# Kernel tuning notes

Measured on AMD Instinct MI355X. Metric: run time of the kernel, lower is better.

Reference implementation:

```python
"""Hybrid diffusion / flow-matching backbone: one inference step through DEPTH shared-weight layers.

Each layer, on both sub-layers: sandwich RMSNorm (pre and post) plus adaLN shift/scale/gate from SiLU(cond).
  token-mixing sub-layer: one combined input projection whose columns feed three parallel branches
    A  bidirectional S5 (complex diagonal SSM, ZOH, associative scan, Re(C h) + D u, GLU)
    B  bidirectional chunked GLA (low-rank data-dependent key-dim decay, per-head RMSNorm, swish output gate)
    C  windowed GQA (+-128 tokens, banded blocks) with a learned per-head sink logit, 2-D axial rotary on latents
  plus the per-branch merge gates; each branch is projected to D_MODEL, merged by per-channel sigmoid gates,
  then one output projection.
  channel-mixing sub-layer: SwiGLU FFN.
Context tokens (modulated by c_ctx) read only context; latent tokens (modulated by c) read the cached
context tensors plus all latent tokens.

Inputs
  x_prompt  (BATCH, SEQ, D_MODEL)            context tokens of new requests
  x_sample  (DEC_BATCH, DEC_SEQ, D_MODEL)    noisy latent tokens, grid rows = DEC_SEQ // GRID_W
  cache_k, cache_v (DEC_BATCH, DEPTH, PAST_LEN, ATT_KV_HEADS, HEAD_DIM)   context keys / values (no rotary)
  state_s5  (DEC_BATCH, DEPTH, 2, S5_GROUPS, S5_STATE, 2)   final context S5 state [direction, group, state, re/im]
  state_gla (DEC_BATCH, DEPTH, 2, GLA_HEADS, GLA_DK, GLA_DV) final context GLA state [direction, head, dk, dv]
  c (DEC_BATCH, D_MODEL) latent conditioning, c_ctx (D_MODEL,) learned context conditioning
Output tuple
  y_prompt      (BATCH, SEQ, D_MODEL)
  y_sample      (DEC_BATCH, DEC_SEQ, D_MODEL)
  new_cache_k   (BATCH, DEPTH, SEQ, ATT_KV_HEADS, HEAD_DIM)
  new_cache_v   (BATCH, DEPTH, SEQ, ATT_KV_HEADS, HEAD_DIM)
  new_state_s5  (BATCH, DEPTH, 2, S5_GROUPS, S5_STATE, 2)
  new_state_gla (BATCH, DEPTH, 2, GLA_HEADS, GLA_DK, GLA_DV)
"""
import math
import jax, jax.numpy as jnp
from jax import lax
import numpy as np

D_MODEL = 1024
BATCH = 16
SEQ = 256
DEPTH = 2
DEC_BATCH = 8
DEC_SEQ = 1024
PAST_LEN = 256

GRID_W = 64
ROPE_BASE = 10000.0
S5_WIDTH = 512
S5_GROUP = 16
S5_GROUPS = S5_WIDTH // S5_GROUP
S5_STATE = 64
GLA_HEADS = 4
GLA_DK = 64
GLA_DV = 128
GLA_QK = GLA_HEADS * GLA_DK
GLA_V = GLA_HEADS * GLA_DV
GLA_RANK = 16
GLA_NORMALIZER = 16.0
GLA_CHUNK = 32
ATT_HEADS = 8
ATT_KV_HEADS = 2
HEAD_DIM = 64
Q_PER_KV = ATT_HEADS // ATT_KV_HEADS
ATT_Q = ATT_HEADS * HEAD_DIM
ATT_KV = ATT_KV_HEADS * HEAD_DIM
WINDOW = 128
ATT_BLOCK = 128
N_BRANCH = 3
BRANCH_W = 512
IN_SIZES = (S5_WIDTH, GLA_QK, GLA_QK, GLA_V, GLA_V, GLA_RANK, GLA_RANK, ATT_Q, ATT_KV, ATT_KV, N_BRANCH * D_MODEL)
D_IN = sum(IN_SIZES)
FFN_HIDDEN = -(-8 * D_MODEL // (3 * 256)) * 256
RMS_EPS = 1e-6


def rmsnorm(x, g):
    xf = x.astype(jnp.float32)
    y = xf * lax.rsqrt(jnp.mean(xf * xf, axis=-1, keepdims=True) + RMS_EPS)
    return (y * g.astype(jnp.float32)).astype(x.dtype)


def axial_rope(x):
    L = x.shape[1]
    rows = L // GRID_W
    row = jnp.repeat(jnp.arange(rows, dtype=jnp.float32), GRID_W)
    col = jnp.tile(jnp.arange(GRID_W, dtype=jnp.float32), rows)
    half = HEAD_DIM // 2
    quarter = half // 2
    inv = ROPE_BASE ** (-jnp.arange(quarter, dtype=jnp.float32) / quarter)

    def rot(xa, pos):
        ang = pos[:, None] * inv[None, :]
        cos = jnp.cos(ang)[None, :, None, :]
        sin = jnp.sin(ang)[None, :, None, :]
        x1, x2 = xa[..., :quarter], xa[..., quarter:]
        return jnp.concatenate([x1 * cos - x2 * sin, x1 * sin + x2 * cos], axis=-1)

    return jnp.concatenate([rot(x[..., :half], row), rot(x[..., half:], col)], axis=-1)


def s5_discretize(lam_re, lam_im, log_step, b_re, b_im):
    lam_re = lam_re.astype(jnp.float32)
    lam_im = lam_im.astype(jnp.float32)
    dt = jnp.exp(log_step.astype(jnp.float32))
    mag = jnp.exp(lam_re * dt)
    ar = mag * jnp.cos(lam_im * dt)
    ai = mag * jnp.sin(lam_im * dt)
    nr, ni = ar - 1.0, ai
    den = lam_re * lam_re + lam_im * lam_im
    fr = (nr * lam_re + ni * lam_im) / den
    fi = (ni * lam_re - nr * lam_im) / den
    b_re = b_re.astype(jnp.float32)
    b_im = b_im.astype(jnp.float32)
    br = fr[..., None] * b_re - fi[..., None] * b_im
    bi = fr[..., None] * b_im + fi[..., None] * b_re
    return ar, ai, br, bi


def s5_scan(u, ar, ai, br, bi, h0_re, h0_im):
    bu_re = jnp.einsum('blgs,gps->blgp', u, br)
    bu_im = jnp.einsum('blgs,gps->blgp', u, bi)
    bu_re = bu_re.at[:, 0].add(ar * h0_re - ai * h0_im)
    bu_im = bu_im.at[:, 0].add(ar * h0_im + ai * h0_re)
    a_re = jnp.broadcast_to(ar, bu_re.shape)
    a_im = jnp.broadcast_to(ai, bu_im.shape)

    def combine(e1, e2):
        a1r, a1i, b1r, b1i = e1
        a2r, a2i, b2r, b2i = e2
        return (a1r * a2r - a1i * a2i, a1r * a2i + a1i * a2r,
                a2r * b1r - a2i * b1i + b2r, a2r * b1i + a2i * b1r + b2i)

    _, _, hr, hi = lax.associative_scan(combine, (a_re, a_im, bu_re, bu_im), axis=1)
    return hr, hi


def s5_branch(u_flat, h0, lp, want_state):
    B_, L, _ = u_flat.shape
    u = u_flat.astype(jnp.float32).reshape(B_, L, S5_GROUPS, S5_GROUP)
    h0 = h0.astype(jnp.float32)
    y = u * lp['s5_d'].astype(jnp.float32).reshape(S5_GROUPS, S5_GROUP)
    finals = []
    for d in range(2):
        ud = u if d == 0 else u[:, ::-1]
        ar, ai, br, bi = s5_discretize(lp['s5_lam_re'][d], lp['s5_lam_im'][d], lp['s5_log_step'][d],
                                       lp['s5_b_re'][d], lp['s5_b_im'][d])
        hr, hi = s5_scan(ud, ar, ai, br, bi, h0[:, d, :, :, 0], h0[:, d, :, :, 1])
        yd = (jnp.einsum('blgp,gsp->blgs', hr, lp['s5_c_re'][d].astype(jnp.float32))
              - jnp.einsum('blgp,gsp->blgs', hi, lp['s5_c_im'][d].astype(jnp.float32)))
        y = y + (yd if d == 0 else yd[:, ::-1])
        if want_state:
            finals.append(jnp.stack([hr[:, -1], hi[:, -1]], axis=-1))
    y = jax.nn.gelu(y.reshape(B_, L, S5_WIDTH))
    a, g = jnp.split(y @ lp['w_glu'].astype(jnp.float32), 2, axis=-1)
    out = (a * jax.nn.sigmoid(g)).astype(u_flat.dtype)
    fin = jnp.stack(finals, axis=1) if want_state else None
    return out, fin


def gla_chunked(q, k, v, gk, s0):
    B_, L, H, _ = q.shape
    n = L // GLA_CHUNK

    def chunk(t):
        return t.reshape(B_, n, GLA_CHUNK, H, t.shape[-1]).transpose(1, 0, 3, 2, 4)

    qc, kc, vc, gc = chunk(q), chunk(k), chunk(v), chunk(gk)
    bcum = jnp.cumsum(gc, axis=3)
    mask = jnp.tril(jnp.ones((GLA_CHUNK, GLA_CHUNK), dtype=bool))
    diff = bcum[..., :, None, :] - bcum[..., None, :, :]
    decay = jnp.exp(jnp.where(mask[:, :, None], diff, -jnp.inf))
    att = jnp.einsum('nbhid,nbhjd,nbhijd->nbhij', qc, kc, decay)
    o_intra = jnp.einsum('nbhij,nbhjv->nbhiv', att, vc)
    blast = bcum[..., -1:, :]
    q_in = qc * jnp.exp(bcum)
    k_out = kc * jnp.exp(blast - bcum)
    d_last = jnp.exp(blast[..., 0, :])

    def step(s, inp):
        qi, ko, vi, dl = inp
        o = jnp.einsum('bhcd,bhdv->bhcv', qi, s)
        s = s * dl[..., None] + jnp.einsum('bhcd,bhcv->bhdv', ko, vi)
        return s, o

    s_fin, o_inter = lax.scan(step, s0, (q_in, k_out, vc, d_last))
    o = (o_intra + o_inter).transpose(1, 0, 3, 2, 4).reshape(B_, L, H, v.shape[-1])
    return o, s_fin


def gla_branch(q_b, k_b, v_b, g_b, lr_f, lr_b, s0, lp, want_state):
    B_, L, _ = q_b.shape
    q = q_b.astype(jnp.float32).reshape(B_, L, GLA_HEADS, GLA_DK) * (GLA_DK ** -0.5)
    k = k_b.astype(jnp.float32).reshape(B_, L, GLA_HEADS, GLA_DK)
    v = v_b.astype(jnp.float32).reshape(B_, L, GLA_HEADS, GLA_DV)
    s0 = s0.astype(jnp.float32)
    o = None
    finals = []
    for d, lr in enumerate((lr_f, lr_b)):
        gk = jax.nn.log_sigmoid(lr.astype(jnp.float32) @ lp['gla_w_gk'][d].astype(jnp.float32)
                                + lp['gla_b_gk'][d].astype(jnp.float32)) / GLA_NORMALIZER
        gk = gk.reshape(B_, L, GLA_HEADS, GLA_DK)
        if d == 0:
            od, sd = gla_chunked(q, k, v, gk, s0[:, 0])
        else:
            od, sd = gla_chunked(q[:, ::-1], k[:, ::-1], v[:, ::-1], gk[:, ::-1], s0[:, 1])
            od = od[:, ::-1]
        o = od if o is None else o + od
        if want_state:
            finals.append(sd)
    o = rmsnorm(o, lp['gla_norm_g']).reshape(B_, L, GLA_V) * jax.nn.silu(g_b.astype(jnp.float32))
    fin = jnp.stack(finals, axis=1) if want_state else None
    return o.astype(q_b.dtype), fin


def context_attention(q, k, v, sink):
    B_, L = q.shape[:2]
    nb = L // ATT_BLOCK
    scale = HEAD_DIM ** -0.5
    qb = q.reshape(B_, nb, ATT_BLOCK, ATT_KV_HEADS, Q_PER_KV, HEAD_DIM).transpose(1, 0, 2, 3, 4, 5)
    sk = sink.astype(jnp.float32).reshape(ATT_KV_HEADS, Q_PER_KV)[None, :, :, None, None]

    def block(qblk):
        s = jnp.einsum('bqkgd,bskd->bkgqs', qblk, k) * scale
        m = jnp.maximum(jnp.max(s, axis=-1, keepdims=True), sk)
        p = jnp.exp(s - m)
        den = jnp.sum(p, axis=-1, keepdims=True) + jnp.exp(sk - m)
        o = jnp.einsum('bkgqs,bskd->bqkgd', p / den, v)
        return o

    o = lax.map(block, qb)
    return o.transpose(1, 0, 2, 3, 4, 5).reshape(B_, L, ATT_Q)


def latent_attention(q, k, v, ck, cv, sink):
    B_, L = q.shape[:2]
    nb = L // ATT_BLOCK
    scale = HEAD_DIM ** -0.5
    qb = q.reshape(B_, nb, ATT_BLOCK, ATT_KV_HEADS, Q_PER_KV, HEAD_DIM)

    def band(t):
        tb = t.reshape(B_, nb, ATT_BLOCK, ATT_KV_HEADS, HEAD_DIM)
        pad = jnp.pad(tb, ((0, 0), (1, 1), (0, 0), (0, 0), (0, 0)))
        return jnp.concatenate([pad[:, :-2], pad[:, 1:-1], pad[:, 2:]], axis=2)

    kw, vw = band(k), band(v)
    qpos = jnp.arange(ATT_BLOCK)[:, None]
    kpos = jnp.arange(3 * ATT_BLOCK)[None, :] - ATT_BLOCK
    abs_k = jnp.arange(nb)[:, None, None] * ATT_BLOCK + kpos[None]
    valid = (jnp.abs(kpos - qpos)[None] <= WINDOW) & (abs_k >= 0) & (abs_k < L)
    s_w = jnp.einsum('bnqkgd,bnskd->bnkgqs', qb, kw) * scale
    s_w = jnp.where(valid[None, :, None, None], s_w, -jnp.inf)
    s_c = jnp.einsum('bnqkgd,bskd->bnkgqs', qb, ck) * scale
    sk = sink.astype(jnp.float32).reshape(ATT_KV_HEADS, Q_PER_KV)[None, None, :, :, None, None]
    m = jnp.maximum(jnp.maximum(jnp.max(s_w, axis=-1, keepdims=True), jnp.max(s_c, axis=-1, keepdims=True)), sk)
    p_w = jnp.exp(s_w - m)
    p_c = jnp.exp(s_c - m)
    inv = 1.0 / (jnp.sum(p_w, axis=-1, keepdims=True) + jnp.sum(p_c, axis=-1, keepdims=True) + jnp.exp(sk - m))
    o = (jnp.einsum('bnkgqs,bnskd->bnqkgd', p_w * inv, vw)
         + jnp.einsum('bnkgqs,bskd->bnqkgd', p_c * inv, cv))
    return o.reshape(B_, L, ATT_Q)


def token_mix(h, lp, ctx):
    B_, L, _ = h.shape
    is_ctx = ctx is None
    z = h @ lp['w_in']
    offs = [int(o) for o in np.cumsum(IN_SIZES)[:-1]]
    u_a, q_b, k_b, v_b, g_b, lr_f, lr_b, q_c, k_c, v_c, gate_logits = jnp.split(z, offs, axis=-1)
    if is_ctx:
        s5_h0 = jnp.zeros((B_, 2, S5_GROUPS, S5_STATE, 2), jnp.float32)
        gla_s0 = jnp.zeros((B_, 2, GLA_HEADS, GLA_DK, GLA_DV), jnp.float32)
    else:
        ck, cv, s5_h0, gla_s0 = ctx
    y_a, s5_fin = s5_branch(u_a, s5_h0, lp, is_ctx)
    y_b, gla_fin = gla_branch(q_b, k_b, v_b, g_b, lr_f, lr_b, gla_s0, lp, is_ctx)
    k_heads = k_c.reshape(B_, L, ATT_KV_HEADS, HEAD_DIM)
    v_heads = v_c.reshape(B_, L, ATT_KV_HEADS, HEAD_DIM)
    q = q_c.astype(jnp.float32).reshape(B_, L, ATT_HEADS, HEAD_DIM)
    k = k_heads.astype(jnp.float32)
    v = v_heads.astype(jnp.float32)
    if is_ctx:
        y_c = context_attention(q, k, v, lp['att_sink'])
        new_ctx = (k_heads, v_heads, s5_fin, gla_fin)
    else:
        y_c = latent_attention(axial_rope(q), axial_rope(k), v, ck.astype(jnp.float32),
                               cv.astype(jnp.float32), lp['att_sink'])
        new_ctx = None
    ys = jnp.stack([y_a, y_b, y_c.astype(h.dtype)], axis=2)
    proj = jnp.einsum('blnc,ncd->blnd', ys, lp['w_branch'])
    gates = jax.nn.sigmoid(gate_logits.reshape(B_, L, N_BRANCH, D_MODEL))
    merged = jnp.sum(gates * proj, axis=2)
    return merged @ lp['w_out'], new_ctx


def swiglu(h, w1, w2):
    a, b = jnp.split(h @ w1, 2, axis=-1)
    return (jax.nn.silu(a) * b) @ w2


def trunk_layer(x, mod, lp, ctx):
    sh1, sc1, g1, sh2, sc2, g2 = jnp.split(mod[:, None, :], 6, axis=-1)
    h = rmsnorm(x, lp['norm_g'][0]) * (1 + sc1) + sh1
    mixed, new_ctx = token_mix(h, lp, ctx)
    x = x + g1 * rmsnorm(mixed, lp['norm_g'][1])
    h = rmsnorm(x, lp['norm_g'][2]) * (1 + sc2) + sh2
    x = x + g2 * rmsnorm(swiglu(h, lp['w_ffn_in'], lp['w_ffn_out']), lp['norm_g'][3])
    return x, new_ctx


def setup_inputs(seed: int = 0) -> dict:
    key = jax.random.key(seed)
    k = jax.random.split(key, 32)
    f32 = jnp.float32

    def nrm(i, shape, scale=1.0):
        return jax.random.normal(k[i], shape, f32) * scale

    s5_shape = (DEPTH, 2, S5_GROUPS, S5_STATE)
    n_idx = jnp.arange(S5_STATE, dtype=f32)
    return {
        'x_prompt': nrm(0, (BATCH, SEQ, D_MODEL)),
        'x_sample': nrm(1, (DEC_BATCH, DEC_SEQ, D_MODEL)),
        'cache_k': nrm(2, (DEC_BATCH, DEPTH, PAST_LEN, ATT_KV_HEADS, HEAD_DIM)),
        'cache_v': nrm(3, (DEC_BATCH, DEPTH, PAST_LEN, ATT_KV_HEADS, HEAD_DIM)),
        'state_s5': nrm(4, (DEC_BATCH, DEPTH, 2, S5_GROUPS, S5_STATE, 2), 0.3),
        'state_gla': nrm(5, (DEC_BATCH, DEPTH, 2, GLA_HEADS, GLA_DK, GLA_DV), 0.5),
        'c': nrm(6, (DEC_BATCH, D_MODEL)),
        'c_ctx': nrm(7, (D_MODEL,)),
        'w_mod': nrm(8, (DEPTH, D_MODEL, 6 * D_MODEL), 0.5 * D_MODEL ** -0.5),
        'b_mod': nrm(9, (DEPTH, 6 * D_MODEL), 0.02),
        'norm_g': 1.0 + nrm(10, (DEPTH, 4, D_MODEL), 0.02),
        'w_in': nrm(11, (DEPTH, D_MODEL, D_IN), D_MODEL ** -0.5),
        's5_lam_re': -0.5 + nrm(12, s5_shape, 0.01),
        's5_lam_im': math.pi * n_idx + nrm(13, s5_shape, 0.01),
        's5_log_step': jax.random.uniform(k[14], s5_shape, f32, math.log(1e-3), math.log(1e-1)),
        's5_b_re': nrm(15, s5_shape + (S5_GROUP,), (2 * S5_GROUP) ** -0.5),
        's5_b_im': nrm(16, s5_shape + (S5_GROUP,), (2 * S5_GROUP) ** -0.5),
        's5_c_re': nrm(17, (DEPTH, 2, S5_GROUPS, S5_GROUP, S5_STATE), (2 * S5_STATE) ** -0.5),
        's5_c_im': nrm(18, (DEPTH, 2, S5_GROUPS, S5_GROUP, S5_STATE), (2 * S5_STATE) ** -0.5),
        's5_d': nrm(19, (DEPTH, S5_WIDTH)),
        'w_glu': nrm(20, (DEPTH, S5_WIDTH, 2 * S5_WIDTH), S5_WIDTH ** -0.5),
        'gla_w_gk': nrm(21, (DEPTH, 2, GLA_RANK, GLA_QK), GLA_RANK ** -0.5),
        'gla_b_gk': nrm(22, (DEPTH, 2, GLA_QK), 0.1),
        'gla_norm_g': 1.0 + nrm(23, (DEPTH, GLA_DV), 0.02),
        'att_sink': nrm(24, (DEPTH, ATT_HEADS), 0.5),
        'w_branch': nrm(25, (DEPTH, N_BRANCH, BRANCH_W, D_MODEL), BRANCH_W ** -0.5),
        'w_out': nrm(26, (DEPTH, D_MODEL, D_MODEL), D_MODEL ** -0.5),
        'w_ffn_in': nrm(27, (DEPTH, D_MODEL, 2 * FFN_HIDDEN), D_MODEL ** -0.5),
        'w_ffn_out': nrm(28, (DEPTH, FFN_HIDDEN, D_MODEL), FFN_HIDDEN ** -0.5),
    }


def reference(x_prompt, x_sample, cache_k, cache_v, state_s5, state_gla, c, c_ctx,
              w_mod, b_mod, norm_g, w_in, s5_lam_re, s5_lam_im, s5_log_step, s5_b_re, s5_b_im,
              s5_c_re, s5_c_im, s5_d, w_glu, gla_w_gk, gla_b_gk, gla_norm_g, att_sink,
              w_branch, w_out, w_ffn_in, w_ffn_out):
    cond_ctx = jax.nn.silu(c_ctx)[None, :]
    cond_lat = jax.nn.silu(c)
    xp, xs = x_prompt, x_sample
    new_k, new_v, new_s5, new_gla = [], [], [], []
    for i in range(DEPTH):
        lp = {
            'norm_g': norm_g[i], 'w_in': w_in[i],
            's5_lam_re': s5_lam_re[i], 's5_lam_im': s5_lam_im[i], 's5_log_step': s5_log_step[i],
            's5_b_re': s5_b_re[i], 's5_b_im': s5_b_im[i], 's5_c_re': s5_c_re[i], 's5_c_im': s5_c_im[i],
            's5_d': s5_d[i], 'w_glu': w_glu[i],
            'gla_w_gk': gla_w_gk[i], 'gla_b_gk': gla_b_gk[i], 'gla_norm_g': gla_norm_g[i],
            'att_sink': att_sink[i], 'w_branch': w_branch[i], 'w_out': w_out[i],
            'w_ffn_in': w_ffn_in[i], 'w_ffn_out': w_ffn_out[i],
        }
        xp, (k_i, v_i, s5_i, gla_i) = trunk_layer(xp, cond_ctx @ w_mod[i] + b_mod[i], lp, None)
        new_k.append(k_i)
        new_v.append(v_i)
        new_s5.append(s5_i)
        new_gla.append(gla_i)
        xs, _ = trunk_layer(xs, cond_lat @ w_mod[i] + b_mod[i], lp,
                            (cache_k[:, i], cache_v[:, i], state_s5[:, i], state_gla[:, i]))
    return (xp, xs, jnp.stack(new_k, axis=1), jnp.stack(new_v, axis=1),
            jnp.stack(new_s5, axis=1), jnp.stack(new_gla, axis=1))
```

## Files before the change

### kernel.hip

```cpp
#include <hip/hip_runtime.h>
#include <cstdio>
#include <cstdint>

#ifndef MK_PER_PHASE
#define MK_PER_PHASE 0
#endif

namespace pg8 {
#define PG8_LAS __attribute__((address_space(3)))
typedef unsigned short bf16_t;
typedef short bf16x8 __attribute__((ext_vector_type(8)));
typedef float f32x4 __attribute__((ext_vector_type(4)));
typedef float f32x2 __attribute__((ext_vector_type(2)));
typedef unsigned u32x4 __attribute__((ext_vector_type(4)));
typedef unsigned u32x2 __attribute__((ext_vector_type(2)));
constexpr int BM = 256, BK = 64, HALF = 128, HTB = HALF * BK * 2  , STAGE_BYTES = 8 * HTB, NXCD = 8, WGM = 8;

__host__ __device__ __forceinline__ int lds_byte(int r, int c) { const int st = (r >> 4) * 2 + (c >> 5), rr = r & 15, cc = c & 31, ob = rr * 64 + cc * 2; return st * 1024 + (ob ^ (((ob >> 9) & 1) << 5)); }
__host__ __device__ __forceinline__ void stage_rc(int b, int& R, int& C) { const int st = b / 1024, sb = b % 1024, swz = sb ^ (((sb >> 9) & 1) << 5); R = (st >> 1) * 16 + swz / 64; C = (st & 1) * 32 + (swz % 64) / 2; }
__host__ __device__ __forceinline__ int perm32(int rho) { const int n = rho >> 4, i = rho & 15; return 8 * (i >> 2) + 4 * n + (i & 3); }

struct Unit { int pm, pn, sel; };
struct Gemm { const bf16_t* A; const bf16_t* Bt; int M, N, K; const bf16_t* A1; const bf16_t* A2; };

struct StaticOrder {
    int nM, nN, nwg, G, c;
    __host__ __device__ void init(int M, int N, int G_, int c_) { nM = M / BM; nN = N / BM; nwg = nM * nN; G = G_; c = c_; }
    __host__ __device__ bool next(int i, Unit& u) const {
        const long L = (long)i * G + c; if (L >= nwg) return false;
        int wgid = (int)L; { const int q = nwg / NXCD, r = nwg % NXCD, xcd = wgid % NXCD, off = wgid / NXCD; wgid = (xcd < r ? xcd * (q + 1) : r * (q + 1) + (xcd - r) * q) + off; }
        const int nig = WGM * nN, gid = wgid / nig, fm = gid * WGM, gsz = (nM - fm) < WGM ? (nM - fm) : WGM;
        u.pm = fm + ((wgid % nig) % gsz); u.pn = (wgid % nig) / gsz; u.sel = 0; return true;
    }
    __device__ __forceinline__ const char* a_base(const Gemm& g, const Unit& u, size_t tstep) const { return (const char*)g.A + (size_t)u.pm * tstep; }
    __device__ __forceinline__ const char* b_base(const Gemm& g, const Unit& u, size_t tstep) const { return (const char*)g.Bt + (size_t)u.pn * tstep; }
};
struct BranchOrder {
    StaticOrder so;
    __host__ __device__ void init(int M, int N, int G_, int c_) { so.init(M, N, G_, c_); }
    __host__ __device__ bool next(int i, Unit& u) const { if (i >= 3) return false; if (!so.next(0, u)) return false; u.sel = i; return true; }
    __device__ __forceinline__ const char* a_base(const Gemm& g, const Unit& u, size_t tstep) const { const bf16_t* a = u.sel == 0 ? g.A : (u.sel == 1 ? g.A1 : g.A2); return (const char*)a + (size_t)u.pm * tstep; }
    __device__ __forceinline__ const char* b_base(const Gemm& g, const Unit& u, size_t tstep) const { return (const char*)g.Bt + (size_t)(u.sel * so.nN + u.pn) * tstep; }
};

__device__ __forceinline__ unsigned cvt_pk_bf16(float lo, float hi) { unsigned r; asm volatile("v_cvt_pk_bf16_f32 %0, %1, %2" : "=v"(r) : "v"(lo), "v"(hi)); return r; }
__device__ __forceinline__ float bf_lo(unsigned w) { return __builtin_bit_cast(float, w << 16); }
__device__ __forceinline__ float bf_hi(unsigned w) { return __builtin_bit_cast(float, w & 0xffff0000u); }
__device__ __forceinline__ float sigmoidf_(float x) { return 1.0f / (1.0f + __expf(-x)); }


struct EpiWin {
    static constexpr bool PERM = false, AFTER_DRAIN = false;
    bf16_t* Z; bf16_t* G; float* outk; float* outv; const float* rope;
    __device__ __forceinline__ void operator()(const f32x4 (&acc)[2][2][4][2], const Unit& u, int wr, int wc, int fr, int fq) const {
        const bool lat = u.pm >= 16;
        int rowb = u.pm * BM + wr * 64 + fr; asm volatile("" : "+v"(rowb));
#pragma unroll
        for (int bj = 0; bj < 2; ++bj) {
            const int c32 = u.pn * BM + bj * HALF + wc * 32;
            if (c32 >= 3072) {
#pragma unroll
                for (int ai = 0; ai < 2; ++ai)
#pragma unroll
                    for (int m = 0; m < 4; ++m) { bf16_t* gp = G + (size_t)(rowb + ai * HALF + m * 16) * 3072 + (c32 - 3072) + 4 * fq;
#pragma unroll
                        for (int n = 0; n < 2; ++n) { const f32x4 v = acc[ai][bj][m][n]; u32x2 w; w.x = cvt_pk_bf16(sigmoidf_(v[0]), sigmoidf_(v[1])); w.y = cvt_pk_bf16(sigmoidf_(v[2]), sigmoidf_(v[3])); *(u32x2*)(gp + 16 * n) = w; } }
            } else if (c32 >= 2848) {
            } else if (lat && c32 >= 2048 && c32 < 2688) {
                const float sc = c32 < 2560 ? 0.125f : 1.0f;
#pragma unroll
                for (int ai = 0; ai < 2; ++ai)
#pragma unroll
                    for (int m = 0; m < 4; ++m) { const int row = rowb + ai * HALF + m * 16, t = (row - 4096) & 1023, pos = (c32 & 32) ? (t & 63) : (t >> 6);
                        const f32x4* rp = (const f32x4*)(rope + (pos * 16 + 4 * fq) * 2); const f32x4 r0 = rp[0], r1 = rp[1];
                        const f32x4 x1 = acc[ai][bj][m][0] * sc, x2 = acc[ai][bj][m][1] * sc;
                        const f32x4 cs = (f32x4){r0[0], r0[2], r1[0], r1[2]}, sn = (f32x4){r0[1], r0[3], r1[1], r1[3]};
                        const f32x4 o1 = x1 * cs - x2 * sn, o2 = x1 * sn + x2 * cs;
                        bf16_t* zp = Z + (size_t)row * 2848 + c32 + 4 * fq;
                        u32x2 w; w.x = cvt_pk_bf16(o1[0], o1[1]); w.y = cvt_pk_bf16(o1[2], o1[3]); *(u32x2*)zp = w;
                        w.x = cvt_pk_bf16(o2[0], o2[1]); w.y = cvt_pk_bf16(o2[2], o2[3]); *(u32x2*)(zp + 16) = w; }
            } else {
                const float sc = ((c32 >= 512 && c32 < 768) || (c32 >= 2048 && c32 < 2560)) ? 0.125f : 1.0f;
                const bool kv32 = (!lat) && c32 >= 2560 && c32 < 2816;
                float* ob = c32 < 2688 ? outk : outv; const int cc = (c32 < 2688 ? c32 - 2560 : c32 - 2688) + 4 * fq;
#pragma unroll
                for (int ai = 0; ai < 2; ++ai)
#pragma unroll
                    for (int m = 0; m < 4; ++m) { const int row = rowb + ai * HALF + m * 16; bf16_t* zp = Z + (size_t)row * 2848 + c32 + 4 * fq;
#pragma unroll
                        for (int n = 0; n < 2; ++n) { const f32x4 v = acc[ai][bj][m][n] * sc; u32x2 w; w.x = cvt_pk_bf16(v[0], v[1]); w.y = cvt_pk_bf16(v[2], v[3]); *(u32x2*)(zp + 16 * n) = w;
                            if (kv32) *(f32x4*)(ob + (size_t)u.pm * 65536 + (size_t)(row & 255) * 128 + cc + 16 * n) = v; } }
            }
        }
    }
};
template <int MODE> struct EpiGlu {
    static constexpr bool PERM = true, AFTER_DRAIN = false;
    bf16_t* O; int ldc;
    __device__ __forceinline__ void operator()(const f32x4 (&acc)[2][2][4][2], const Unit& u, int wr, int wc, int fr, int fq) const {
        int row0 = u.pm * BM + wr * 64 + fr; asm volatile("" : "+v"(row0)); const int col0 = u.pn * HALF + wc * 32 + 8 * fq;
#pragma unroll
        for (int ai = 0; ai < 2; ++ai)
#pragma unroll
            for (int m = 0; m < 4; ++m) { bf16_t* rowp = O + (size_t)(row0 + ai * HALF + m * 16) * ldc + col0;
                f32x4 v[2];
#pragma unroll
                for (int n = 0; n < 2; ++n) { const f32x4 a = acc[ai][0][m][n], b = acc[ai][1][m][n];
#pragma unroll
                    for (int j = 0; j < 4; ++j) v[n][j] = MODE == 0 ? a[j] * sigmoidf_(b[j]) : a[j] * sigmoidf_(a[j]) * b[j]; }
                u32x4 w; w.x = cvt_pk_bf16(v[0][0], v[0][1]); w.y = cvt_pk_bf16(v[0][2], v[0][3]); w.z = cvt_pk_bf16(v[1][0], v[1][1]); w.w = cvt_pk_bf16(v[1][2], v[1][3]);
                *(u32x4*)rowp = w; }
    }
};
struct EpiBranch {
    static constexpr bool PERM = false, AFTER_DRAIN = false;
    const bf16_t* G; float* MF; bf16_t* MB;
    __device__ __forceinline__ void operator()(const f32x4 (&acc)[2][2][4][2], const Unit& u, int wr, int wc, int fr, int fq) const {
        int row0 = u.pm * BM + wr * 64 + fr; asm volatile("" : "+v"(row0)); const int col0 = u.pn * BM + wc * 32 + 4 * fq, sel = u.sel;
#pragma unroll
        for (int ai = 0; ai < 2; ++ai)
#pragma unroll
            for (int m = 0; m < 4; ++m) { const size_t row = (size_t)(row0 + ai * HALF + m * 16);
#pragma unroll
                for (int bj = 0; bj < 2; ++bj)
#pragma unroll
                    for (int n = 0; n < 2; ++n) { const int col = col0 + bj * HALF + n * 16;
                        const u32x2 gw = *(const u32x2*)(G + row * 3072 + sel * 1024 + col);
                        f32x4 v = acc[ai][bj][m][n] * (f32x4){bf_lo(gw.x), bf_hi(gw.x), bf_lo(gw.y), bf_hi(gw.y)};
                        if (sel > 0) v += *(const f32x4*)(MF + row * 1024 + col);
                        if (sel < 2) *(f32x4*)(MF + row * 1024 + col) = v;
                        else { u32x2 w; w.x = cvt_pk_bf16(v[0], v[1]); w.y = cvt_pk_bf16(v[2], v[3]); *(u32x2*)(MB + row * 1024 + col) = w; } } }
    }
};
struct EpiF32 {
    static constexpr bool PERM = false, AFTER_DRAIN = false;
    float* C; int ldc;
    __device__ __forceinline__ void operator()(const f32x4 (&acc)[2][2][4][2], const Unit& u, int wr, int wc, int fr, int fq) const {
        int row0 = u.pm * BM + wr * 64 + fr; asm volatile("" : "+v"(row0)); const int col0 = u.pn * BM + wc * 32 + 4 * fq;
#pragma unroll
        for (int ai = 0; ai < 2; ++ai)
#pragma unroll
            for (int m = 0; m < 4; ++m) { float* rowp = C + (size_t)(row0 + ai * HALF + m * 16) * ldc + col0;
#pragma unroll
                for (int bj = 0; bj < 2; ++bj)
#pragma unroll
                    for (int n = 0; n < 2; ++n) *(f32x4*)(rowp + bj * HALF + n * 16) = acc[ai][bj][m][n]; }
    }
};

template <class Epi, class Sched, bool ALIGN_EPI>
__device__ __forceinline__ void gemm_phase(PG8_LAS unsigned char* lds, const Gemm g, const Sched& S, const Epi& E, const int tid) {
    const int wid = __builtin_amdgcn_readfirstlane(tid >> 6), lane = tid & 63, wr = wid >> 2, wc = wid & 3, fr = lane & 15, fq = lane >> 4;
    const int K = g.K, nt = K / BK;
    unsigned voffA[2], voffB[2];
#pragma unroll
    for (int i = 0; i < 2; ++i) { int R, C; stage_rc(tid * 16 + i * 8192, R, C); const int Rb = Epi::PERM ? ((R & ~31) + perm32(R & 31)) : R;
        voffA[i] = (unsigned)(R * K + C) * 2u; voffB[i] = (unsigned)(Rb * K + C) * 2u; }
    const size_t kstep = (size_t)(BK * 2);
    const size_t hstep = (size_t)HALF * K * 2;
    const size_t tstep = 2 * hstep;
    const unsigned ldsw = (unsigned)wid * 1024u;
    const int aoff = lds_byte(wr * 64 + fr, fq * 8), boff = lds_byte(wc * 32 + fr, fq * 8);
#define PG8_SA(b, h) (((b) * 2 + (h)) * HTB)
#define PG8_SB(b, h) ((4 + (b) * 2 + (h)) * HTB)
#define PG8_STAGE(bufoff, gbase, voff) do { _Pragma("unroll") for (int _i = 0; _i < 2; ++_i) \
        __builtin_amdgcn_global_load_lds((const unsigned*)((const char*)(gbase) + (voff)[_i]), (PG8_LAS unsigned*)(lds + (bufoff) + ldsw + _i * 8192), 16, 0, 0); } while (0)
#define PG8_LDA(dst, b, h) do { _Pragma("unroll") for (int m = 0; m < 4; ++m) _Pragma("unroll") for (int k = 0; k < 2; ++k) dst[m][k] = *(const PG8_LAS bf16x8*)(lds + PG8_SA(b, h) + aoff + m * 2048 + k * 1024); } while (0)
#define PG8_LDB(dst, b, h) do { _Pragma("unroll") for (int n = 0; n < 2; ++n) _Pragma("unroll") for (int k = 0; k < 2; ++k) dst[n][k] = *(const PG8_LAS bf16x8*)(lds + PG8_SB(b, h) + boff + n * 2048 + k * 1024); } while (0)
#define PG8_MMA(ai, bj, At, Bt) do { __builtin_amdgcn_s_setprio(1); _Pragma("unroll") for (int m = 0; m < 4; ++m) _Pragma("unroll") for (int n = 0; n < 2; ++n) _Pragma("unroll") for (int k = 0; k < 2; ++k) \
        acc[ai][bj][m][n] = __builtin_amdgcn_mfma_f32_16x16x32_bf16(Bt[n][k], At[m][k], acc[ai][bj][m][n], 0, 0, 0); __builtin_amdgcn_s_setprio(0); } while (0)
#define PG8_WAIT_V(n) asm volatile("s_waitcnt vmcnt(" #n ")" ::: "memory")
#define PG8_WAIT_L(n) asm volatile("s_waitcnt lgkmcnt(" #n ")" ::: "memory")
#define PG8_BAR __builtin_amdgcn_s_barrier()
#define PG8_SCHED __builtin_amdgcn_sched_barrier(0)
    Unit cur, nxt; int ui = 0;
    if (!S.next(0, cur)) return;
    f32x4 acc[2][2][4][2];
#pragma unroll
    for (int a = 0; a < 2; ++a)
#pragma unroll
        for (int b = 0; b < 2; ++b)
#pragma unroll
            for (int m = 0; m < 4; ++m)
#pragma unroll
                for (int n = 0; n < 2; ++n) acc[a][b][m][n] = (f32x4){0.f, 0.f, 0.f, 0.f};
    bf16x8 At[4][2], B0[2][2], B1[2][2];
    const char* cA = S.a_base(g, cur, tstep); const char* cB = S.b_base(g, cur, tstep);
    PG8_STAGE(PG8_SB(0, 0), cB, voffB); PG8_STAGE(PG8_SB(0, 1), cB + hstep, voffB); PG8_STAGE(PG8_SA(0, 0), cA, voffA); PG8_STAGE(PG8_SA(0, 1), cA + hstep, voffA);
    if (wr == 1) PG8_BAR;
    PG8_WAIT_V(2); PG8_BAR;
    PG8_STAGE(PG8_SB(1, 0), cB + kstep, voffB); PG8_STAGE(PG8_SA(1, 0), cA + kstep, voffA); PG8_STAGE(PG8_SB(1, 1), cB + hstep + kstep, voffB);
    PG8_WAIT_V(6); PG8_BAR;
    for (;;) {
        const bool has_next = S.next(ui + 1, nxt);
        const char* nA = has_next ? S.a_base(g, nxt, tstep) : cA; const char* nB = has_next ? S.b_base(g, nxt, tstep) : cB;
        for (int t = 0; t < nt; t += 2) {
            const bool last = (t == nt - 2);
            const char* a1 = cA + (size_t)(t + 1) * kstep;
            const char* a2 = last ? nA : cA + (size_t)(t + 2) * kstep; const char* b2 = last ? nB : cB + (size_t)(t + 2) * kstep;
            const char* a3 = a2 + kstep; const char* b3 = b2 + kstep;
            PG8_LDB(B0, 0, 0); PG8_LDB(B1, 0, 1); PG8_SCHED; PG8_LDA(At, 0, 0); PG8_STAGE(PG8_SA(1, 1), a1 + hstep, voffA);
            PG8_WAIT_V(8); PG8_WAIT_L(0); PG8_BAR; PG8_MMA(0, 0, At, B0); PG8_MMA(0, 1, At, B1); PG8_BAR; PG8_SCHED;
            PG8_LDA(At, 0, 1); PG8_STAGE(PG8_SB(0, 0), b2, voffB); PG8_STAGE(PG8_SB(0, 1), b2 + hstep, voffB); PG8_STAGE(PG8_SA(0, 0), a2, voffA);
            PG8_WAIT_V(8); PG8_WAIT_L(0); PG8_BAR; PG8_MMA(1, 0, At, B0); PG8_MMA(1, 1, At, B1); PG8_BAR; PG8_SCHED;
            PG8_LDB(B0, 1, 0); PG8_LDB(B1, 1, 1); PG8_SCHED; PG8_LDA(At, 1, 0); PG8_STAGE(PG8_SA(0, 1), a2 + hstep, voffA);
            PG8_WAIT_V(8); PG8_WAIT_L(0); PG8_BAR; PG8_MMA(0, 0, At, B0); PG8_MMA(0, 1, At, B1); PG8_BAR; PG8_SCHED;
            PG8_LDA(At, 1, 1); PG8_STAGE(PG8_SB(1, 0), b3, voffB); PG8_STAGE(PG8_SB(1, 1), b3 + hstep, voffB); PG8_STAGE(PG8_SA(1, 0), a3, voffA);
            PG8_WAIT_V(8); PG8_WAIT_L(0); PG8_BAR; PG8_MMA(1, 0, At, B0); PG8_MMA(1, 1, At, B1); PG8_BAR; PG8_SCHED;
        }
        if constexpr (ALIGN_EPI) { if (wr == 0) PG8_BAR; }
        E(acc, cur, wr, wc, fr, fq);
        if (!has_next) break;
#pragma unroll
        for (int a = 0; a < 2; ++a)
#pragma unroll
            for (int b = 0; b < 2; ++b)
#pragma unroll
                for (int m = 0; m < 4; ++m)
#pragma unroll
                    for (int n = 0; n < 2; ++n) acc[a][b][m][n] = (f32x4){0.f, 0.f, 0.f, 0.f};
        cur = nxt; cA = nA; cB = nB; ++ui;
        if constexpr (ALIGN_EPI) { if (wr == 1) PG8_BAR; }
    }
    PG8_WAIT_V(0);
    if constexpr (!ALIGN_EPI) { if (wr == 0) PG8_BAR; }
    PG8_BAR;
#undef PG8_SA
#undef PG8_SB
#undef PG8_STAGE
#undef PG8_LDA
#undef PG8_LDB
#undef PG8_MMA
#undef PG8_WAIT_V
#undef PG8_WAIT_L
#undef PG8_BAR
#undef PG8_SCHED
}
}

constexpr int NWAVES = 8;
constexpr int DM = 1024, M_CTX = 4096, M_TOK = 12288, L_CTX = 256, L_LAT = 1024;
constexpr int ZP = 2848, GP = 3072, NZ = 6144, D_IN = 5920, FFH = 2816, FF2 = 5632;
constexpr float RMS_EPS = 1e-6f;
constexpr size_t O_Y = 0, O_CK = 12582912, O_CV = 13631488, O_S5 = 14680064, O_GLA = 14942208, O_END = 17039360;
enum { I_XP = 0, I_XS, I_CK, I_CV, I_SS5, I_SGLA, I_C, I_CCTX, I_WMOD, I_BMOD, I_NORMG, I_WIN, I_LRE, I_LIM, I_LSTEP, I_BRE, I_BIM, I_CRE, I_CIM, I_S5D, I_WGLU, I_WGK, I_BGK, I_GNG, I_SINK, I_WBR, I_WOUT, I_W1, I_W2, N_IN };

constexpr size_t MiB = 1u << 20;
constexpr size_t WS_CTL = 0, CTL_ZERO_BYTES = 64 * 1024;
constexpr size_t WS_MOD = 64 * 1024;
constexpr size_t WS_ROPE = 512 * 1024;
constexpr size_t WS_CKV = 1 * MiB;
constexpr size_t WS_W = 3 * MiB;
constexpr size_t WS_XN = 38 * MiB;
constexpr size_t WS_Z = 62 * MiB;
constexpr size_t WS_G = 129 * MiB;
constexpr size_t WS_GS = 201 * MiB;
constexpr size_t WS_Y = 225 * MiB;
constexpr size_t WS_END = 249 * MiB;
constexpr size_t WO_IN = 0, WO_GLU = 6291456, WO_BR = 6815744, WO_OUT = 8388608, WO_W1 = 9437184, WO_W2 = 15204352, WO_END = 18087936;
static_assert(WS_W + WO_END * 2 <= WS_XN && WS_XN + (size_t)M_TOK * 1024 * 2 <= WS_Z && WS_Z + (size_t)M_TOK * ZP * 2 <= WS_G && WS_G + (size_t)M_TOK * GP * 2 <= WS_GS && WS_GS + (size_t)M_TOK * 1024 * 2 <= WS_Y && WS_Y + (size_t)M_TOK * 1024 * 2 <= WS_END, "d_ws map");
constexpr int CW_BAR = 1024;

constexpr int RING_OFF = 0, RING_BYTES = 131072;
constexpr int LDSCTL_OFF = RING_BYTES, MISC_OFF = LDSCTL_OFF + 320;
constexpr int LDS_BYTES = 147456;
static_assert(MISC_OFF + 128 <= LDS_BYTES, "LDS map");

#define GAS __attribute__((address_space(1)))
#define LAS __attribute__((address_space(3)))
typedef unsigned short bf16;
typedef unsigned v4u __attribute__((ext_vector_type(4)));
typedef unsigned v2u __attribute__((ext_vector_type(2)));
typedef float f32x4 __attribute__((ext_vector_type(4)));
#define LDS_WAIT() asm volatile("s_waitcnt lgkmcnt(0)" ::: "memory")
__device__ __forceinline__ unsigned f2bf(float f) { unsigned u = __builtin_bit_cast(unsigned, f); return (u + 0x7fffu + ((u >> 16) & 1u)) >> 16; }
__device__ __forceinline__ unsigned pk2(float lo, float hi) { return f2bf(lo) | (f2bf(hi) << 16); }
__device__ __forceinline__ float bf2f(bf16 b) { return __builtin_bit_cast(float, ((unsigned)b) << 16); }
__device__ __forceinline__ float bflo(unsigned w) { return __builtin_bit_cast(float, w << 16); }
__device__ __forceinline__ float bfhi(unsigned w) { return __builtin_bit_cast(float, w & 0xffff0000u); }

#define XB_TMO      128
#define XB_XCNT(j)  (256  + 64 * (j))
#define XB_XSUB(j)  (1280 + 64 * (j))
#define XB_XGEN(j)  (2304 + 64 * (j))
#define XB_TOP      3328
#define XB_TOPGEN   3392
#define XCD_BAR_WORDS 3456
#define XB_SPIN_CAP (1u << 22)

__device__ __forceinline__ unsigned xb_ld(unsigned* p)              { return __hip_atomic_load(p, __ATOMIC_RELAXED, __HIP_MEMORY_SCOPE_AGENT); }
__device__ __forceinline__ unsigned xb_add(unsigned* p, unsigned v) { return __hip_atomic_fetch_add(p, v, __ATOMIC_RELAXED, __HIP_MEMORY_SCOPE_AGENT); }
__device__ __forceinline__ unsigned xb_xcc_id() { return (unsigned)__builtin_amdgcn_s_getreg((3 << 11) | 20) & 0xFu; }
#define XB_SPIN(cond, bar) do { unsigned _sp = 0; while (cond) { __builtin_amdgcn_s_sleep(1); \
    if ((++_sp & 255u) == 0u) { if (xb_ld(&(bar)[XB_TMO])) break; if (_sp > XB_SPIN_CAP) { atomicAdd(&(bar)[XB_TMO], 1u); break; } } } } while (0)

struct XcdBarrier {
    unsigned* bar; unsigned x;
    volatile LAS unsigned* st;
};

__device__ __forceinline__ XcdBarrier xcd_barrier_post(unsigned* bar, volatile LAS unsigned* st) {
    XcdBarrier b; b.bar = bar; b.x = xb_xcc_id(); b.st = st;
    if (threadIdx.x == 0) (void)xb_add(&bar[XB_XCNT(b.x)], 1u);
    return b;
}
__device__ __forceinline__ void xcd_barrier_complete(unsigned* bar, unsigned x, unsigned& nloc, unsigned& nx) {
    const unsigned G = gridDim.x * gridDim.y * gridDim.z;
    unsigned sum, cnt, mine, sp = 0u;
    for (;;) {
        sum = 0u; cnt = 0u; mine = 0u;
#pragma unroll
        for (unsigned j = 0; j < 16; ++j) { const unsigned c = xb_ld(&bar[XB_XCNT(j)]); sum += c; cnt += (c > 0u) ? 1u : 0u; mine = (j == x) ? c : mine; }
        if (sum == G) break;
        __builtin_amdgcn_s_sleep(1);
        if ((++sp & 255u) == 0u) { if (xb_ld(&bar[XB_TMO])) break; if (sp > XB_SPIN_CAP) { atomicAdd(&bar[XB_TMO], 1u); break; } }
    }
    nloc = mine > 0u ? mine : 1u; nx = cnt > 0u ? cnt : 1u;
}

__device__ __forceinline__ void xcd_barrier(const XcdBarrier& b) {
    asm volatile("s_waitcnt vmcnt(0)" ::: "memory");
    __syncthreads();
    if (threadIdx.x == 0) {
        unsigned* bar = b.bar;
        __builtin_amdgcn_s_waitcnt(0);
        unsigned nloc = b.st[0], nx = b.st[1];
        if (nloc == 0u) { xcd_barrier_complete(bar, b.x, nloc, nx); b.st[0] = nloc; b.st[1] = nx; }
        const unsigned old = xb_add(&bar[XB_XSUB(b.x)], 1u);
        const unsigned gen = old / nloc;
        if (old + 1u == (gen + 1u) * nloc) {
            __builtin_amdgcn_fence(__ATOMIC_RELEASE, "agent");
            asm volatile("s_waitcnt vmcnt(0)" ::: "memory");
            const unsigned og = xb_add(&bar[XB_TOP], 1u);
            const unsigned tg = og / nx;
            if (og + 1u == (tg + 1u) * nx) xb_add(&bar[XB_TOPGEN], 1u);
            else XB_SPIN(xb_ld(&bar[XB_TOPGEN]) == tg, bar);
            __builtin_amdgcn_fence(__ATOMIC_ACQUIRE, "agent");
            xb_add(&bar[XB_XGEN(b.x)], 1u);
            asm volatile("s_waitcnt vmcnt(0)" ::: "memory");
        } else {
            XB_SPIN(xb_ld(&bar[XB_XGEN(b.x)]) == gen, bar);
            __builtin_amdgcn_fence(__ATOMIC_ACQUIRE, "agent");
            asm volatile("s_waitcnt vmcnt(0)" ::: "memory");
        }
    }
    __syncthreads();
}


struct Args { const float* in[N_IN]; float* out; unsigned char* ws; int ph_lo, ph_hi; };
static_assert(sizeof(Args) == (N_IN + 2) * 8 + 8, "Args has no padding");
typedef const float* cfptr_t;
typedef const __attribute__((address_space(4))) cfptr_t* kargs_t;
struct Frame {
    unsigned char* lds;
    int tid, lane, wave, G, bid;
    kargs_t in; float* out; unsigned char* ws;
};
__device__ __forceinline__ float wave_sum(float v) {
#pragma unroll
    for (int o = 1; o < 64; o <<= 1) v += __shfl_xor(v, o);
    return v;
}
__device__ __forceinline__ const float* xin_row(const Frame& F, int row) { return row < M_CTX ? F.in[I_XP] + (size_t)row * DM : F.in[I_XS] + (size_t)(row - M_CTX) * DM; }
__device__ __forceinline__ int path_of(int row) { return row < M_CTX ? 0 : 1 + ((row - M_CTX) >> 10); }

__device__ __forceinline__ int map_row(int mapk, int n0) {
    if (mapk == 0) return n0;
    if (mapk == 1) { if (n0 < 2048) return n0; if (n0 < 2080) return 2816 + (n0 - 2048); if (n0 < 2848) return 2048 + (n0 - 2080); return 3072 + (n0 - 2848); }
    const int half = mapk == 2 ? 512 : 2816;
    if (n0 < half) return (n0 / 128) * 256 + (n0 % 128);
    const int s = n0 - half; return (s / 128) * 256 + 128 + (s % 128);
}
__device__ __forceinline__ void p0_transpose_item(const float* W, int K, int N, bf16* WT, int mapk, float* scr, int item, int lane) {
    const int nblk = N / 32, kb = item / nblk, nb = item % nblk, k0 = 64 * kb, n0 = 32 * nb, d0 = map_row(mapk, n0);
#pragma unroll 8
    for (int i = 0; i < 32; ++i) { const int kk = 2 * i + (lane >> 5); scr[kk * 33 + (lane & 31)] = W[(size_t)(k0 + kk) * N + n0 + (lane & 31)]; }
    LDS_WAIT(); asm volatile("" ::: "memory");
    const int c = lane & 7;
#pragma unroll
    for (int j = 0; j < 4; ++j) { const int n = (lane >> 3) + 8 * j; const float* s = scr + (8 * c) * 33 + n;
        v4u o; o.x = pk2(s[0 * 33], s[1 * 33]); o.y = pk2(s[2 * 33], s[3 * 33]); o.z = pk2(s[4 * 33], s[5 * 33]); o.w = pk2(s[6 * 33], s[7 * 33]);
        *(v4u*)(WT + (size_t)(d0 + n) * K + k0 + 8 * c) = o; }
    LDS_WAIT(); asm volatile("" ::: "memory");
}
__device__ __forceinline__ void convert_weights(const Frame& F, int l) {
    float* scr = (float*)(F.lds + RING_OFF + F.wave * 16384);
    bf16* WT = (bf16*)(F.ws + WS_W);
    const int gw = F.bid * NWAVES + F.wave, NGW = F.G * NWAVES;
    constexpr int I0 = 16 * 185, I1 = 8 * 32, I2 = 3 * 8 * 32, I3 = 16 * 32, I4 = 16 * 176, I5 = 44 * 32;
    for (int it = gw; it < I0 + I1 + I2 + I3 + I4 + I5; it += NGW) {
        int r = it;
        if (r < I0) { p0_transpose_item(F.in[I_WIN] + (size_t)l * 1024 * D_IN, 1024, D_IN, WT + WO_IN, 1, scr, r, F.lane); continue; } r -= I0;
        if (r < I1) { p0_transpose_item(F.in[I_WGLU] + (size_t)l * 512 * 1024, 512, 1024, WT + WO_GLU, 2, scr, r, F.lane); continue; } r -= I1;
        if (r < I2) { const int n = r / 256; p0_transpose_item(F.in[I_WBR] + (size_t)(l * 3 + n) * 512 * 1024, 512, 1024, WT + WO_BR + (size_t)n * 1024 * 512, 0, scr, r % 256, F.lane); continue; } r -= I2;
        if (r < I3) { p0_transpose_item(F.in[I_WOUT] + (size_t)l * 1024 * 1024, 1024, 1024, WT + WO_OUT, 0, scr, r, F.lane); continue; } r -= I3;
        if (r < I4) { p0_transpose_item(F.in[I_W1] + (size_t)l * 1024 * FF2, 1024, FF2, WT + WO_W1, 3, scr, r, F.lane); continue; } r -= I4;
        p0_transpose_item(F.in[I_W2] + (size_t)l * FFH * 1024, FFH, 1024, WT + WO_W2, 0, scr, r, F.lane);
    }
}
__device__ __forceinline__ void mod_items(const Frame& F) {
    float* SC = (float*)(F.lds);
    float* RED = (float*)(F.lds + 40960);
    float* MOD = (float*)(F.ws + WS_MOD);
    if (F.bid >= 192) return;
    for (int i = F.tid; i < 9 * 1024; i += NWAVES * 64) { const float c = i < 1024 ? F.in[I_CCTX][i] : F.in[I_C][i - 1024]; SC[i] = c / (1.0f + __expf(-c)); }
    __syncthreads();
    const int item = F.bid, l = item / 96, col = (item % 96) * 64 + F.lane;
    const float* wm = F.in[I_WMOD] + ((size_t)l * 1024 + F.wave * 128) * 6144 + col;
    float acc[9];
#pragma unroll
    for (int r = 0; r < 9; ++r) acc[r] = 0.f;
#pragma unroll 8
    for (int kk = 0; kk < 128; ++kk) { const float wv = wm[(size_t)kk * 6144]; const int k = F.wave * 128 + kk;
#pragma unroll
        for (int r = 0; r < 9; ++r) acc[r] += SC[r * 1024 + k] * wv; }
#pragma unroll
    for (int r = 0; r < 9; ++r) RED[(F.wave * 9 + r) * 64 + F.lane] = acc[r];
    __syncthreads();
    for (int o = F.tid; o < 576; o += NWAVES * 64) { const int r = o >> 6, ln = o & 63; float s = F.in[I_BMOD][l * 6144 + (item % 96) * 64 + ln];
#pragma unroll
        for (int w = 0; w < 8; ++w) s += RED[(w * 9 + r) * 64 + ln];
        MOD[(size_t)(l * 9 + r) * 6144 + (item % 96) * 64 + ln] = s; }
    __syncthreads();
}
__device__ __forceinline__ void p0_prologue(const Frame& F) {
    mod_items(F);
    const int gt = F.bid * (NWAVES * 64) + F.tid, NGT = F.G * NWAVES * 64;
    if (gt < 1024) { const int pos = gt >> 4, q = gt & 15; const float inv = powf(10000.0f, -(float)q / 16.0f), ang = (float)pos * inv; float* rp = (float*)(F.ws + WS_ROPE); rp[gt * 2] = cosf(ang); rp[gt * 2 + 1] = sinf(ang); }
    { bf16* ck = (bf16*)(F.ws + WS_CKV); bf16* cv = ck + 524288;
      for (int i = gt; i < 524288; i += NGT) { const int c = i & 127, j = (i >> 7) & 255, b = (i >> 15) & 7, l = i >> 18; const size_t s = ((size_t)((b * 2 + l) * 256 + j)) * 128 + c;
          ck[i] = (bf16)f2bf(F.in[I_CK][s]); cv[i] = (bf16)f2bf(F.in[I_CV][s]); } }
    convert_weights(F, 0);
}

__device__ __forceinline__ void norm_phase(const Frame& F, int l, int mode) {
    const int gw = F.bid * NWAVES + F.wave, NGW = F.G * NWAVES;
    const float* MOD = (const float*)(F.ws + WS_MOD);
    const float* RAW = (const float*)(F.ws + WS_Z);
    bf16* XN = (bf16*)(F.ws + WS_XN);
    float* X = F.out + O_Y;
    for (int row = gw; row < M_TOK; row += NGW) {
        const int pb = path_of(row);
        const float* modl = MOD + (size_t)(l * 9 + pb) * 6144;
        const float* ng = F.in[I_NORMG] + l * 4096;
        const float* xs = (mode == 2 || l == 1) ? X + (size_t)row * DM : xin_row(F, row);
        f32x4 xv[4];
#pragma unroll
        for (int j = 0; j < 4; ++j) xv[j] = ((const f32x4*)xs)[F.lane + 64 * j];
        if (mode >= 1) {
            f32x4 rv[4]; float ss = 0.f;
#pragma unroll
            for (int j = 0; j < 4; ++j) { rv[j] = ((const f32x4*)(RAW + (size_t)row * DM))[F.lane + 64 * j]; ss += rv[j].x * rv[j].x + rv[j].y * rv[j].y + rv[j].z * rv[j].z + rv[j].w * rv[j].w; }
            const float rstd = 1.0f / sqrtf(wave_sum(ss) * (1.0f / DM) + RMS_EPS);
            const float* gate = modl + (mode == 1 ? 2048 : 5120); const float* nga = ng + (mode == 1 ? 1024 : 3072);
#pragma unroll
            for (int j = 0; j < 4; ++j) { const f32x4 gv = ((const f32x4*)gate)[F.lane + 64 * j], nv = ((const f32x4*)nga)[F.lane + 64 * j]; xv[j] = xv[j] + gv * (rv[j] * rstd * nv); ((f32x4*)(X + (size_t)row * DM))[F.lane + 64 * j] = xv[j]; }
        }
        if (mode == 2 && l == 1) continue;
        const int ln = mode == 2 ? l + 1 : l;
        const float* modn = MOD + (size_t)(ln * 9 + pb) * 6144;
        const float* ngb = F.in[I_NORMG] + ln * 4096 + (mode == 1 ? 2048 : 0);
        const float* sc = modn + (mode == 1 ? 4096 : 1024); const float* sh = modn + (mode == 1 ? 3072 : 0);
        float ss = 0.f;
#pragma unroll
        for (int j = 0; j < 4; ++j) ss += xv[j].x * xv[j].x + xv[j].y * xv[j].y + xv[j].z * xv[j].z + xv[j].w * xv[j].w;
        const float rstd = 1.0f / sqrtf(wave_sum(ss) * (1.0f / DM) + RMS_EPS);
#pragma unroll
        for (int j = 0; j < 4; ++j) { const f32x4 nv = ((const f32x4*)ngb)[F.lane + 64 * j], sv = ((const f32x4*)sc)[F.lane + 64 * j], hv = ((const f32x4*)sh)[F.lane + 64 * j];
            const f32x4 o = xv[j] * rstd * nv * (sv + 1.0f) + hv; v2u w; w.x = pk2(o.x, o.y); w.y = pk2(o.z, o.w); ((v2u*)(XN + (size_t)row * DM))[F.lane + 64 * j] = w; }
    }
}

__device__ __forceinline__ float gelu_tanh(float x) { const float u = 0.7978845608028654f * (x + 0.044715f * x * x * x); return 0.5f * x * (1.0f + tanhf(u)); }
typedef float f32x16 __attribute__((ext_vector_type(16)));
typedef short bf16x8 __attribute__((ext_vector_type(8)));
typedef short bf16x4 __attribute__((ext_vector_type(4)));
#define MFMA32(a, b, c) __builtin_amdgcn_mfma_f32_32x32x16_bf16((a), (b), (c), 0, 0, 0)
typedef __bf16 bf16pair_t __attribute__((ext_vector_type(2)));
#define DOT2(a, b, c) __builtin_amdgcn_fdot2_f32_bf16(__builtin_bit_cast(bf16pair_t, (unsigned)(a)), __builtin_bit_cast(bf16pair_t, (unsigned)(b)), (c), false)
__device__ __forceinline__ unsigned cvtpk(float lo, float hi) { unsigned r; asm("v_cvt_pk_bf16_f32 %0, %1, %2" : "=v"(r) : "v"(lo), "v"(hi)); return r; }
__device__ __forceinline__ int crow(int r, int hh) { return (r & 3) + 8 * (r >> 2) + 4 * hh; }
__device__ __forceinline__ bf16x8 acc_frag(const f32x16& a, int s) {
    v4u w; w.x = cvtpk(a[8 * s + 0], a[8 * s + 1]); w.y = cvtpk(a[8 * s + 2], a[8 * s + 3]); w.z = cvtpk(a[8 * s + 4], a[8 * s + 5]); w.w = cvtpk(a[8 * s + 6], a[8 * s + 7]);
    return __builtin_bit_cast(bf16x8, w);
}
__device__ __forceinline__ bf16x8 cat4(bf16x4 a, bf16x4 b) { return __builtin_shufflevector(a, b, 0, 1, 2, 3, 4, 5, 6, 7); }

typedef float f32x4m __attribute__((ext_vector_type(4)));
constexpr int S5_HS = 272, S5_WB = 33 * S5_HS;
__device__ __forceinline__ float gelu_fast(float x) { const float u = 0.7978845608028654f * (x + 0.044715f * x * x * x); const float e = __expf(2.0f * u); return 0.5f * x * (2.0f - 2.0f / (1.0f + e)); }
__device__ __forceinline__ void s5_item(const Frame& F, int l, int item) {
    const int w = F.wave, lane = F.lane, hh = lane >> 5, c31 = lane & 31, l15 = lane & 15, l4 = lane >> 4, pair = item * 4 + (w >> 1), d = w & 1;
    const bool lat = pair < 256; const int pp = lat ? pair : pair - 256, b = pp >> 5, g = pp & 31;
    const int L = lat ? L_LAT : L_CTX, row0 = lat ? M_CTX + b * L_LAT : b * L_CTX, nch = L >> 5;
    const bf16* Z = (const bf16*)(F.ws + WS_Z); bf16* SS = (bf16*)(F.ws + WS_XN);
    unsigned char* Hb = F.lds + w * S5_WB;
    float ar[2], ai[2]; bf16x8 bfr[4], cfr[4]; float hr[2], hi[2];
#pragma unroll
    for (int q = 0; q < 2; ++q) {
        const int pidx = ((l * 2 + d) * 32 + g) * 64 + 32 * q + c31;
        const float lre = F.in[I_LRE][pidx], lim = F.in[I_LIM][pidx], dt = expf(F.in[I_LSTEP][pidx]);
        const float mag = expf(lre * dt); float sn, cs; sincosf(lim * dt, &sn, &cs);
        ar[q] = mag * cs; ai[q] = mag * sn; const float nr = ar[q] - 1.0f, ni = ai[q], den = lre * lre + lim * lim;
        const float fr = (nr * lre + ni * lim) / den, fi = (ni * lre - nr * lim) / den;
        const f32x4* brp = (const f32x4*)(F.in[I_BRE] + (size_t)pidx * 16 + 8 * hh); const f32x4* bip = (const f32x4*)(F.in[I_BIM] + (size_t)pidx * 16 + 8 * hh);
        const f32x4 br0 = brp[0], br1 = brp[1], bi0 = bip[0], bi1 = bip[1];
        v4u wr_, wi_;
        wr_.x = cvtpk(fr * br0[0] - fi * bi0[0], fr * br0[1] - fi * bi0[1]); wr_.y = cvtpk(fr * br0[2] - fi * bi0[2], fr * br0[3] - fi * bi0[3]); wr_.z = cvtpk(fr * br1[0] - fi * bi1[0], fr * br1[1] - fi * bi1[1]); wr_.w = cvtpk(fr * br1[2] - fi * bi1[2], fr * br1[3] - fi * bi1[3]);
        wi_.x = cvtpk(fr * bi0[0] + fi * br0[0], fr * bi0[1] + fi * br0[1]); wi_.y = cvtpk(fr * bi0[2] + fi * br0[2], fr * bi0[3] + fi * br0[3]); wi_.z = cvtpk(fr * bi1[0] + fi * br1[0], fr * bi1[1] + fi * br1[1]); wi_.w = cvtpk(fr * bi1[2] + fi * br1[2], fr * bi1[3] + fi * br1[3]);
        bfr[q] = __builtin_bit_cast(bf16x8, wr_); bfr[2 + q] = __builtin_bit_cast(bf16x8, wi_);
        hr[q] = 0.f; hi[q] = 0.f;
        if (lat) { const size_t si = ((size_t)((((b * 2 + l) * 2 + d) * 32 + g) * 64 + 32 * q + c31)) * 2; hr[q] = F.in[I_SS5][si]; hi[q] = F.in[I_SS5][si + 1]; }
    }
#pragma unroll
    for (int kk = 0; kk < 4; ++kk) {
        const size_t cb = ((size_t)(((l * 2 + d) * 32 + g) * 16 + l15)) * 64 + kk * 16 + 4 * l4;
        const f32x4 cr = *(const f32x4*)(F.in[I_CRE] + cb), ci = *(const f32x4*)(F.in[I_CIM] + cb);
        v4u wc_; wc_.x = cvtpk(cr[0], -ci[0]); wc_.y = cvtpk(cr[1], -ci[1]); wc_.z = cvtpk(cr[2], -ci[2]); wc_.w = cvtpk(cr[3], -ci[3]);
        cfr[kk] = __builtin_bit_cast(bf16x8, wc_);
    }
    const float dsk = F.in[I_S5D][l * 512 + g * 16 + l15];
    asm volatile("" ::: "memory");
    const f32x16 zero16 = {0.f, 0.f, 0.f, 0.f, 0.f, 0.f, 0.f, 0.f, 0.f, 0.f, 0.f, 0.f, 0.f, 0.f, 0.f, 0.f};
    bf16x8 unext = *(const bf16x8*)(Z + (size_t)(row0 + (d ? L - 1 - c31 : c31)) * ZP + g * 16 + 8 * hh);
    for (int c0 = 0; c0 < nch; ++c0) {
        int c = c0; asm volatile("" : "+s"(c));
        const bf16x8 uf = unext;
        if (c + 1 < nch) { const int tau = 32 * (c + 1) + c31; unext = *(const bf16x8*)(Z + (size_t)(row0 + (d ? L - 1 - tau : tau)) * ZP + g * 16 + 8 * hh); }
        const f32x16 bur0 = MFMA32(uf, bfr[0], zero16), bur1 = MFMA32(uf, bfr[1], zero16), bui0 = MFMA32(uf, bfr[2], zero16), bui1 = MFMA32(uf, bfr[3], zero16);
#pragma unroll
        for (int g8 = 0; g8 < 8; ++g8) {
            float r0 = hr[0], i0 = hi[0], r1 = hr[1], i1 = hi[1];
            unsigned char* hrow = (hh == (g8 & 1)) ? Hb + (4 * g8) * S5_HS : Hb + 32 * S5_HS - 0 * S5_HS;
            const int rstep = (hh == (g8 & 1)) ? S5_HS : 0;
#pragma unroll
            for (int i = 0; i < 4; ++i) { const int r = 4 * (g8 >> 1) + i;
                const float n0 = ar[0] * r0 - ai[0] * i0 + bur0[r], m0 = ar[0] * i0 + ai[0] * r0 + bui0[r]; r0 = n0; i0 = m0;
                const float n1 = ar[1] * r1 - ai[1] * i1 + bur1[r], m1 = ar[1] * i1 + ai[1] * r1 + bui1[r]; r1 = n1; i1 = m1;
                *(unsigned*)(hrow + i * rstep + c31 * 4) = cvtpk(r0, i0); *(unsigned*)(hrow + i * rstep + (32 + c31) * 4) = cvtpk(r1, i1); }
            { auto t = __builtin_amdgcn_permlane32_swap(__float_as_uint(r0), __float_as_uint(r0), false, false); hr[0] = __uint_as_float(t[g8 & 1]); }
            { auto t = __builtin_amdgcn_permlane32_swap(__float_as_uint(i0), __float_as_uint(i0), false, false); hi[0] = __uint_as_float(t[g8 & 1]); }
            { auto t = __builtin_amdgcn_permlane32_swap(__float_as_uint(r1), __float_as_uint(r1), false, false); hr[1] = __uint_as_float(t[g8 & 1]); }
            { auto t = __builtin_amdgcn_permlane32_swap(__float_as_uint(i1), __float_as_uint(i1), false, false); hi[1] = __uint_as_float(t[g8 & 1]); }
        }
        f32x4m y0 = {0.f, 0.f, 0.f, 0.f}, y1 = {0.f, 0.f, 0.f, 0.f};
#pragma unroll
        for (int kk = 0; kk < 4; ++kk) {
            y0 = __builtin_amdgcn_mfma_f32_16x16x32_bf16(*(const bf16x8*)(Hb + l15 * S5_HS + (kk * 32 + 8 * l4) * 2), cfr[kk], y0, 0, 0, 0);
            y1 = __builtin_amdgcn_mfma_f32_16x16x32_bf16(*(const bf16x8*)(Hb + (16 + l15) * S5_HS + (kk * 32 + 8 * l4) * 2), cfr[kk], y1, 0, 0, 0);
        }
        const bool fin = c >= (nch >> 1);
#pragma unroll
        for (int mt = 0; mt < 2; ++mt)
#pragma unroll
            for (int r = 0; r < 4; ++r) { const int tau = 32 * c + 16 * mt + 4 * l4 + r, t = d ? L - 1 - tau : tau; const size_t row = (size_t)(row0 + t);
                bf16* sp = SS + row * 512 + g * 16 + l15; float y = mt ? y1[r] : y0[r];
                if (fin) y = gelu_fast(y + bf2f(*sp) + dsk * bf2f(Z[row * ZP + g * 16 + l15]));
                *sp = (bf16)f2bf(y); }
        if (c == (nch >> 1) - 1) __syncthreads();
    }
    if (!lat && hh == 0) {
#pragma unroll
        for (int q = 0; q < 2; ++q) { float* so = F.out + O_S5 + ((size_t)((((b * 2 + l) * 2 + d) * 32 + g) * 64 + 32 * q + c31)) * 2; so[0] = hr[q]; so[1] = hi[q]; }
    }
    __syncthreads();
}
constexpr int GL_VS = 36, GL_QT = 0, GL_KT = 4608, GL_KTT = 9216, GL_VT = 14336, GL_EB = 24576, GL_BUF = 24832, GL_LR = 2 * GL_BUF, GL_DIR = 2 * GL_BUF + 8192;
static_assert(2 * GL_DIR <= RING_BYTES, "GLA LDS");
__device__ __forceinline__ void gla_item(const Frame& F, int l, int item) {
    const bool lat = item < 32; const int ii = lat ? item : item - 32, b = ii >> 2, h = ii & 3;
    const int L = lat ? L_LAT : L_CTX, row0 = lat ? M_CTX + b * L_LAT : b * L_CTX, nch = L >> 5;
    const int d = F.wave >> 2, sl = F.wave & 3, lane = F.lane, hh = lane >> 5, c31 = lane & 31;
    const bf16* Z = (const bf16*)(F.ws + WS_Z); bf16* GS = (bf16*)(F.ws + WS_GS);
    unsigned char* ldd = F.lds + d * GL_DIR;
    const int dka = sl * 16 + (lane & 15), tg = lane >> 4;
    unsigned wgp[8];
#pragma unroll
    for (int r = 0; r < 8; ++r) wgp[r] = cvtpk(F.in[I_WGK][((size_t)((l * 2 + d) * 16 + 2 * r)) * 256 + h * 64 + dka], F.in[I_WGK][((size_t)((l * 2 + d) * 16 + 2 * r + 1)) * 256 + h * 64 + dka]);
    const float bg = F.in[I_BGK][(l * 2 + d) * 256 + h * 64 + dka];
    const int dt = sl * 64 + lane;
    f32x16 S0, S1;
#pragma unroll
    for (int r = 0; r < 16; ++r) {
        const size_t sb = ((size_t)((((b * 2 + l) * 2 + d) * 4 + h) * 64)) * 128 + sl * 32 + c31;
        const float* sp = F.in[I_SGLA] + (lat ? sb : (size_t)0); const float lm = lat ? 1.f : 0.f;
        S0[r] = sp[(size_t)crow(r, hh) * 128] * lm; S1[r] = sp[(size_t)(32 + crow(r, hh)) * 128] * lm; }
    asm volatile("" ::: "memory");
#define GLA_LR_LOAD(kb, r0_, r1_) do { const int tau = 256 * (kb) + dt, t = d ? L - 1 - tau : tau; const bf16* zr = Z + (size_t)(row0 + t) * ZP + 2816 + d * 16; r0_ = *(const v4u*)zr; r1_ = *(const v4u*)(zr + 8); } while (0)
#define GLA_LR_WRITE(r0_, r1_) do { *(v4u*)(ldd + GL_LR + dt * 32) = r0_; *(v4u*)(ldd + GL_LR + dt * 32 + 16) = r1_; } while (0)
#define GLA_IN_LOAD(c, qk_, vv_) do { \
        _Pragma("unroll") for (int e = 0; e < 8; ++e) { const int tau = 32 * (c) + 8 * tg + e, t = d ? L - 1 - tau : tau; const bf16* zr = Z + (size_t)(row0 + t) * ZP; \
            qk_[e] = (unsigned)zr[512 + h * 64 + dka] | ((unsigned)zr[768 + h * 64 + dka] << 16); } \
        _Pragma("unroll") for (int k2 = 0; k2 < 2; ++k2) { const int rho = (lane & 15) + 16 * k2, sg = (lane >> 4) + 4 * sl, tau = 32 * (c) + rho, t = d ? L - 1 - tau : tau; \
            vv_[k2] = *(const v4u*)(Z + (size_t)(row0 + t) * ZP + 1024 + h * 128 + sg * 8); } } while (0)
#define GLA_STEP_A(c, qk_, vv_) do { unsigned char* bufp = ldd + ((c) & 1) * GL_BUF; \
        float gk[8]; \
        _Pragma("unroll") for (int e = 0; e < 8; ++e) { const unsigned char* lrp = ldd + GL_LR + (32 * ((c) & 7) + 8 * tg + e) * 32; const v4u a0 = *(const v4u*)lrp, a1 = *(const v4u*)(lrp + 16); \
            float x = DOT2(a0.x, wgp[0], bg); x = DOT2(a0.y, wgp[1], x); x = DOT2(a0.z, wgp[2], x); x = DOT2(a0.w, wgp[3], x); x = DOT2(a1.x, wgp[4], x); x = DOT2(a1.y, wgp[5], x); x = DOT2(a1.z, wgp[6], x); x = DOT2(a1.w, wgp[7], x); \
            gk[e] = (fminf(x, 0.f) - __logf(1.0f + __expf(-fabsf(x)))) * 0.0625f; } \
        _Pragma("unroll") for (int e = 1; e < 8; ++e) gk[e] += gk[e - 1]; \
        { const float tot = gk[7]; float p1 = __shfl_up(tot, 16), p2 = __shfl_up(tot, 32), p3 = __shfl_up(tot, 48); const float pre = (tg >= 1 ? p1 : 0.f) + (tg >= 2 ? p2 : 0.f) + (tg >= 3 ? p3 : 0.f); \
          _Pragma("unroll") for (int e = 0; e < 8; ++e) gk[e] += pre; } \
        unsigned kt8[4]; \
        _Pragma("unroll") for (int e = 0; e < 8; ++e) { const int rho = 8 * tg + e; const float ep = __expf(gk[e]), em = __builtin_amdgcn_rcpf(ep); const float qv = bflo(qk_[e]) * ep, kv = bfhi(qk_[e]) * em; \
            const unsigned pq = cvtpk(qv, kv); ((bf16*)(bufp + GL_QT))[rho * 72 + dka] = (bf16)(pq & 0xffff); ((bf16*)(bufp + GL_KT))[rho * 72 + dka] = (bf16)(pq >> 16); \
            if (e & 1) kt8[e >> 1] |= pq & 0xffff0000u; else kt8[e >> 1] = pq >> 16; } \
        *(v4u*)(bufp + GL_KTT + dka * 80 + tg * 16) = (v4u){kt8[0], kt8[1], kt8[2], kt8[3]}; \
        if (tg == 3) ((float*)(bufp + GL_EB))[dka] = __expf(gk[7]); \
        _Pragma("unroll") for (int k2 = 0; k2 < 2; ++k2) { const int rho = (lane & 15) + 16 * k2, sg = (lane >> 4) + 4 * sl; const v4u vv = vv_[k2]; bf16* vt = (bf16*)(bufp + GL_VT) + (sg * 8) * GL_VS + rho; \
            vt[0] = (bf16)(vv.x & 0xffff); vt[GL_VS] = (bf16)(vv.x >> 16); vt[2 * GL_VS] = (bf16)(vv.y & 0xffff); vt[3 * GL_VS] = (bf16)(vv.y >> 16); vt[4 * GL_VS] = (bf16)(vv.z & 0xffff); vt[5 * GL_VS] = (bf16)(vv.z >> 16); vt[6 * GL_VS] = (bf16)(vv.w & 0xffff); vt[7 * GL_VS] = (bf16)(vv.w >> 16); } \
    } while (0)
    unsigned qk[8]; v4u vv2[2]; v4u lr0 = {0u, 0u, 0u, 0u}, lr1 = lr0;
    { int cz = 0; asm volatile("" : "+s"(cz)); GLA_LR_LOAD(cz, lr0, lr1); GLA_LR_WRITE(lr0, lr1); GLA_IN_LOAD(cz, qk, vv2); __syncthreads(); GLA_STEP_A(cz, qk, vv2); }
    __syncthreads();
    for (int c0 = 0; c0 < nch; ++c0) {
        int c = c0; asm volatile("" : "+s"(c));
        const bool more = c + 1 < nch;
        if (more) GLA_IN_LOAD(c + 1, qk, vv2);
        if (more && ((c + 1) & 7) == 7 && c + 2 < nch) GLA_LR_LOAD((c + 2) >> 3, lr0, lr1);
        const unsigned char* bufp = ldd + (c & 1) * GL_BUF;
        const bf16* QT = (const bf16*)(bufp + GL_QT); const bf16* KT = (const bf16*)(bufp + GL_KT); const bf16* KTT = (const bf16*)(bufp + GL_KTT); const bf16* VT = (const bf16*)(bufp + GL_VT); const float* EB = (const float*)(bufp + GL_EB);
        f32x16 at = {0.f, 0.f, 0.f, 0.f, 0.f, 0.f, 0.f, 0.f, 0.f, 0.f, 0.f, 0.f, 0.f, 0.f, 0.f, 0.f};
#pragma unroll
        for (int s = 0; s < 4; ++s) at = MFMA32(*(const bf16x8*)(KT + c31 * 72 + 16 * s + 8 * hh), *(const bf16x8*)(QT + c31 * 72 + 16 * s + 8 * hh), at);
#pragma unroll
        for (int r = 0; r < 16; ++r) if (crow(r, hh) > c31) at[r] = 0.f;
        f32x16 o = {0.f, 0.f, 0.f, 0.f, 0.f, 0.f, 0.f, 0.f, 0.f, 0.f, 0.f, 0.f, 0.f, 0.f, 0.f, 0.f};
#pragma unroll
        for (int s = 0; s < 2; ++s) {
            o = MFMA32(cat4(*(const bf16x4*)(QT + c31 * 72 + 16 * s + 4 * hh), *(const bf16x4*)(QT + c31 * 72 + 16 * s + 8 + 4 * hh)), acc_frag(S0, s), o);
            o = MFMA32(cat4(*(const bf16x4*)(QT + c31 * 72 + 32 + 16 * s + 4 * hh), *(const bf16x4*)(QT + c31 * 72 + 32 + 16 * s + 8 + 4 * hh)), acc_frag(S1, s), o);
        }
        const bf16* vtr = VT + (sl * 32 + c31) * GL_VS;
#pragma unroll
        for (int s = 0; s < 2; ++s) o = MFMA32(acc_frag(at, s), cat4(*(const bf16x4*)(vtr + 16 * s + 4 * hh), *(const bf16x4*)(vtr + 16 * s + 8 + 4 * hh)), o);
#pragma unroll
        for (int r = 0; r < 16; r += 2) { const unsigned po = cvtpk(o[r], o[r + 1]); const int tau = 32 * c + crow(r, hh), t = d ? L - 1 - tau : tau, t1 = d ? t - 1 : t + 1;
            bf16* gp = GS + (size_t)d * M_TOK * 512 + h * 128 + sl * 32 + c31; gp[(size_t)(row0 + t) * 512] = (bf16)(po & 0xffff); gp[(size_t)(row0 + t1) * 512] = (bf16)(po >> 16); }
#pragma unroll
        for (int s = 0; s < 2; ++s) { const bf16x8 vb = cat4(*(const bf16x4*)(vtr + 16 * s + 8 * hh), *(const bf16x4*)(vtr + 16 * s + 8 * hh + 4));
            S0 = MFMA32(*(const bf16x8*)(KTT + c31 * 40 + 16 * s + 8 * hh), vb, S0); S1 = MFMA32(*(const bf16x8*)(KTT + (32 + c31) * 40 + 16 * s + 8 * hh), vb, S1); }
#pragma unroll
        for (int g4 = 0; g4 < 4; ++g4) { const f32x4 e0 = *(const f32x4*)(EB + 8 * g4 + 4 * hh), e1 = *(const f32x4*)(EB + 32 + 8 * g4 + 4 * hh);
#pragma unroll
            for (int i = 0; i < 4; ++i) { S0[4 * g4 + i] *= e0[i]; S1[4 * g4 + i] *= e1[i]; } }
        if (more) {
            if (((c + 1) & 7) == 0) { GLA_LR_WRITE(lr0, lr1); __syncthreads(); }
            GLA_STEP_A(c + 1, qk, vv2);
        }
        __syncthreads();
    }
#undef GLA_STEP_A
#undef GLA_IN_LOAD
#undef GLA_LR_LOAD
#undef GLA_LR_WRITE
    if (!lat) {
#pragma unroll
        for (int r = 0; r < 16; ++r) { float* so = F.out + O_GLA + ((size_t)((((b * 2 + l) * 2 + d) * 4 + h) * 64)) * 128 + sl * 32 + c31;
            so[(size_t)crow(r, hh) * 128] = S0[r]; so[(size_t)(32 + crow(r, hh)) * 128] = S1[r]; }
    }
    __syncthreads();
}
__device__ __forceinline__ void gla_combine_rows(const Frame& F, int l) {
    const bf16* Z = (const bf16*)(F.ws + WS_Z); const bf16* GS = (const bf16*)(F.ws + WS_GS); bf16* YB = (bf16*)(F.ws + WS_Y);
    const int gw = F.bid * NWAVES + F.wave, NGW = F.G * NWAVES;
    const float* gn = F.in[I_GNG] + l * 128 + 2 * F.lane; const float gn0 = gn[0], gn1 = gn[1];
    for (int u0 = gw * 4; u0 < M_TOK * 4; u0 += NGW * 4) {
        unsigned a[4], bb[4], gg[4];
#pragma unroll
        for (int k = 0; k < 4; ++k) { const int u = u0 + k; const size_t row = (size_t)(u >> 2); const int c = (u & 3) * 128 + 2 * F.lane;
            a[k] = *(const unsigned*)(GS + row * 512 + c); bb[k] = *(const unsigned*)(GS + (size_t)M_TOK * 512 + row * 512 + c); gg[k] = *(const unsigned*)(Z + row * ZP + 1536 + c); }
#pragma unroll
        for (int k = 0; k < 4; ++k) { const int u = u0 + k; const size_t row = (size_t)(u >> 2); const int c = (u & 3) * 128 + 2 * F.lane;
            const float o0 = bflo(a[k]) + bflo(bb[k]), o1 = bfhi(a[k]) + bfhi(bb[k]);
            const float rstd = 1.0f / sqrtf(wave_sum(o0 * o0 + o1 * o1) * (1.0f / 128.0f) + RMS_EPS);
            const float g0 = bflo(gg[k]), g1 = bfhi(gg[k]);
            *(unsigned*)(YB + row * 512 + c) = pk2(o0 * rstd * gn0 * (g0 / (1.0f + __expf(-g0))), o1 * rstd * gn1 * (g1 / (1.0f + __expf(-g1)))); }
    }
}
constexpr int AT_K = 0, AT_VT = 4608, AT_BUF = 9728;
__device__ __forceinline__ void attn_item(const Frame& F, int l, int item) {
    const bool lat = item < 256; const int ii = lat ? item : item - 256;
    const int b = lat ? ii >> 5 : ii >> 3, kvh = lat ? (ii >> 4) & 1 : (ii >> 2) & 1, qt = lat ? ii & 15 : ii & 3;
    const int L = lat ? L_LAT : L_CTX, row0 = lat ? M_CTX + b * L_LAT : b * L_CTX, q0 = qt * 64;
    const int w = F.wave, lane = F.lane, hh = lane >> 5, c31 = lane & 31, hq = kvh * 4 + (w >> 1), tq = q0 + 32 * (w & 1) + c31;
    const bf16* Z = (const bf16*)(F.ws + WS_Z); bf16* YC = (bf16*)(F.ws + WS_Y) + (size_t)M_TOK * 512;
    const bf16* ck = (const bf16*)(F.ws + WS_CKV) + (size_t)((l * 8 + b) * 256) * 128 + kvh * 64; const bf16* cv = ck + 524288;
    const int j0 = lat ? (q0 - 128 < 0 ? 0 : q0 - 128) : 0, j1 = lat ? (q0 + 192 > L ? L : q0 + 192) : L;
    const int nw = (j1 - j0) >> 5, nt = lat ? nw + 8 : nw;
    bf16x8 qf[4];
    { const bf16* qp = Z + (size_t)(row0 + tq) * ZP + 2048 + hq * 64 + 8 * hh;
#pragma unroll
      for (int s = 0; s < 4; ++s) qf[s] = *(const bf16x8*)(qp + 16 * s); }
    f32x16 O0 = {0.f, 0.f, 0.f, 0.f, 0.f, 0.f, 0.f, 0.f, 0.f, 0.f, 0.f, 0.f, 0.f, 0.f, 0.f, 0.f}, O1 = O0;
    float m = F.in[I_SINK][l * 8 + hq], ls = 1.0f;
    const int st = (w & 3) * 64 + lane, skey = (st & 15) + 16 * ((st >> 4) & 1), sseg = st >> 5; const bool isk = w < 4;
#define AT_SRC(kt) ((kt) < nw ? Z + (size_t)(row0 + j0 + 32 * (kt) + skey) * ZP + (isk ? 2560 : 2688) + kvh * 64 + sseg * 8 : (isk ? ck : cv) + (size_t)(32 * ((kt) - nw) + skey) * 128 + sseg * 8)
#define AT_WRITE(kt, val) do { unsigned char* bp = F.lds + ((kt) & 1) * AT_BUF; \
        if (isk) *(v4u*)(bp + AT_K + skey * 144 + sseg * 16) = (val); \
        else { bf16* vt = (bf16*)(bp + AT_VT) + (sseg * 8) * 36 + skey; vt[0] = (bf16)((val).x & 0xffff); vt[36] = (bf16)((val).x >> 16); vt[72] = (bf16)((val).y & 0xffff); vt[108] = (bf16)((val).y >> 16); \
               vt[144] = (bf16)((val).z & 0xffff); vt[180] = (bf16)((val).z >> 16); vt[216] = (bf16)((val).w & 0xffff); vt[252] = (bf16)((val).w >> 16); } } while (0)
    { const v4u v0 = *(const v4u*)AT_SRC(0); AT_WRITE(0, v0); }
    __syncthreads();
    for (int kt0 = 0; kt0 < nt; ++kt0) {
        int kt = kt0; asm volatile("" : "+s"(kt));
        v4u pre = {0u, 0u, 0u, 0u}; if (kt + 1 < nt) pre = *(const v4u*)AT_SRC(kt + 1);
        const unsigned char* bp = F.lds + (kt & 1) * AT_BUF; const bf16* KT = (const bf16*)(bp + AT_K); const bf16* VT = (const bf16*)(bp + AT_VT);
        f32x16 sc = {0.f, 0.f, 0.f, 0.f, 0.f, 0.f, 0.f, 0.f, 0.f, 0.f, 0.f, 0.f, 0.f, 0.f, 0.f, 0.f};
#pragma unroll
        for (int s = 0; s < 4; ++s) sc = MFMA32(*(const bf16x8*)(KT + c31 * 72 + 16 * s + 8 * hh), qf[s], sc);
        if (lat && kt < nw) { const int jb = j0 + 32 * kt - tq;
#pragma unroll
            for (int r = 0; r < 16; ++r) { const int dj = jb + crow(r, hh); if (dj > 128 || dj < -128) sc[r] = -INFINITY; } }
        float mx = sc[0];
#pragma unroll
        for (int r = 1; r < 16; ++r) mx = fmaxf(mx, sc[r]);
        mx = fmaxf(mx, __shfl_xor(mx, 32));
        const float mn = fmaxf(m, mx), al = __expf(m - mn); m = mn;
        float ps = 0.f;
#pragma unroll
        for (int r = 0; r < 16; ++r) { sc[r] = __expf(sc[r] - mn); ps += sc[r]; }
        ps += __shfl_xor(ps, 32); ls = ls * al + ps;
#pragma unroll
        for (int r = 0; r < 16; ++r) { O0[r] *= al; O1[r] *= al; }
#pragma unroll
        for (int s = 0; s < 2; ++s) { const bf16x8 pf = acc_frag(sc, s);
            O0 = MFMA32(cat4(*(const bf16x4*)(VT + c31 * 36 + 16 * s + 4 * hh), *(const bf16x4*)(VT + c31 * 36 + 16 * s + 8 + 4 * hh)), pf, O0);
            O1 = MFMA32(cat4(*(const bf16x4*)(VT + (32 + c31) * 36 + 16 * s + 4 * hh), *(const bf16x4*)(VT + (32 + c31) * 36 + 16 * s + 8 + 4 * hh)), pf, O1); }
        if (kt + 1 < nt) AT_WRITE(kt + 1, pre);
        __syncthreads();
    }
#undef AT_SRC
#undef AT_WRITE
    const float inv = 1.0f / ls;
    bf16* op = YC + (size_t)(row0 + tq) * 512 + hq * 64 + 4 * hh;
#pragma unroll
    for (int g = 0; g < 4; ++g) {
        v2u w0; w0.x = cvtpk(O0[4 * g] * inv, O0[4 * g + 1] * inv); w0.y = cvtpk(O0[4 * g + 2] * inv, O0[4 * g + 3] * inv); *(v2u*)(op + 8 * g) = w0;
        v2u w1; w1.x = cvtpk(O1[4 * g] * inv, O1[4 * g + 1] * inv); w1.y = cvtpk(O1[4 * g + 2] * inv, O1[4 * g + 3] * inv); *(v2u*)(op + 32 + 8 * g) = w1; }
}
__device__ __forceinline__ void mixer_phase(const Frame& F, int l) {
    unsigned* qhead = (unsigned*)(F.ws + WS_CTL) + 64 * (1 + l);
    volatile unsigned* slot = (volatile unsigned*)(F.lds + MISC_OFF) + 12;
    for (;;) {
        if (F.tid == 0) *slot = __hip_atomic_fetch_add(qhead, 1u, __ATOMIC_RELAXED, __HIP_MEMORY_SCOPE_AGENT);
        __syncthreads();
        int it = __builtin_amdgcn_readfirstlane((int)*slot);
        if (it >= 672) break;
        int kind, idx;
        if (it < 32) { kind = 1; idx = it; } else if (it < 96) { kind = 0; idx = it - 32; } else if (it < 352) { kind = 2; idx = it - 96; }
        else if (it < 416) { kind = 1; idx = it - 352 + 32; } else if (it < 544) { kind = 0; idx = it - 416 + 64; } else { kind = 2; idx = it - 544 + 256; }
        Frame G = F;
        { int tid = F.tid; asm volatile("" : "+v"(tid)); asm volatile("" : "+s"(idx)); G.tid = tid; G.lane = tid & 63; G.wave = __builtin_amdgcn_readfirstlane(tid >> 6); }
        if (kind == 0) s5_item(G, l, idx);
        else if (kind == 1) gla_item(G, l, idx);
        else attn_item(G, l, idx);
    }
    __syncthreads();
}

constexpr int N_PHASES = 20;
__global__ void __launch_bounds__(NWAVES * 64, 2) fwd_kernel(Args args) {
    extern __shared__ __attribute__((aligned(16))) unsigned char lds[];
    Frame F;
    F.lds = lds; F.tid = threadIdx.x; F.lane = F.tid & 63; F.wave = __builtin_amdgcn_readfirstlane(F.tid >> 6); F.G = gridDim.x; F.bid = blockIdx.x;
    F.in = (kargs_t)__builtin_amdgcn_kernarg_segment_ptr();
    F.out = (float*)F.in[N_IN]; F.ws = (unsigned char*)F.in[N_IN + 1];
    LAS unsigned char* llds = (LAS unsigned char*)lds;
    for (int u = F.tid; u < (LDS_BYTES - LDSCTL_OFF) / 4; u += NWAVES * 64) ((LAS unsigned*)(llds + LDSCTL_OFF))[u] = 0u;
    __syncthreads();
    XcdBarrier bar; bar.bar = (unsigned*)(F.ws + WS_CTL) + CW_BAR; bar.x = 0; bar.st = nullptr;
    const int ph_lo = args.ph_lo, ph_hi = args.ph_hi;
    if (ph_hi - ph_lo > 1) bar = xcd_barrier_post((unsigned*)(F.ws + WS_CTL) + CW_BAR, (volatile LAS unsigned*)(llds + MISC_OFF) + 8);
    for (int ph = ph_lo; ph < ph_hi; ++ph) {
        { kargs_t kp = (kargs_t)__builtin_amdgcn_kernarg_segment_ptr(); asm volatile("" : "+s"(kp)); F.in = kp; F.out = (float*)kp[N_IN]; F.ws = (unsigned char*)kp[N_IN + 1]; }
        { int tid = threadIdx.x; asm volatile("" : "+v"(tid)); int bid = blockIdx.x; asm volatile("" : "+s"(bid));
          F.tid = tid; F.lane = tid & 63; F.wave = __builtin_amdgcn_readfirstlane(tid >> 6); F.bid = bid; }
        unsigned char* ws = F.ws;
        bf16* WT = (bf16*)(ws + WS_W);
        if (ph == 0) p0_prologue(F);
        else if (ph == 1) norm_phase(F, 0, 0);
        else {
            const int l = (ph - 2) / 9, s = (ph - 2) % 9;
            if (s == 0) {
                pg8::Gemm g{(const bf16*)(ws + WS_XN), WT + WO_IN, M_TOK, NZ, 1024, nullptr, nullptr}; pg8::StaticOrder S; S.init(M_TOK, NZ, F.G, F.bid);
                pg8::EpiWin E{(bf16*)(ws + WS_Z), (bf16*)(ws + WS_G), F.out + O_CK + l * 32768, F.out + O_CV + l * 32768, (const float*)(ws + WS_ROPE)};
                pg8::gemm_phase<pg8::EpiWin, pg8::StaticOrder, true>(llds + RING_OFF, g, S, E, F.tid);
            } else if (s == 1) {
                mixer_phase(F, l);
            } else if (s == 2) {
                gla_combine_rows(F, l);
                pg8::Gemm g{(const bf16*)(ws + WS_XN), WT + WO_GLU, M_TOK, 1024, 512, nullptr, nullptr}; pg8::StaticOrder S; S.init(M_TOK, 1024, F.G, F.bid);
                pg8::EpiGlu<0> E{(bf16*)(ws + WS_XN) + (size_t)M_TOK * 512, 512};
                pg8::gemm_phase<pg8::EpiGlu<0>, pg8::StaticOrder, true>(llds + RING_OFF, g, S, E, F.tid);
            } else if (s == 3) {
                pg8::Gemm g{(const bf16*)(ws + WS_XN) + (size_t)M_TOK * 512, WT + WO_BR, M_TOK, 1024, 512, (const bf16*)(ws + WS_Y), (const bf16*)(ws + WS_Y) + (size_t)M_TOK * 512};
                pg8::BranchOrder S; S.init(M_TOK, 1024, F.G, F.bid);
                pg8::EpiBranch E{(const bf16*)(ws + WS_G), (float*)(ws + WS_Z), (bf16*)(ws + WS_GS)};
                pg8::gemm_phase<pg8::EpiBranch, pg8::BranchOrder, true>(llds + RING_OFF, g, S, E, F.tid);
            } else if (s == 4) {
                pg8::Gemm g{(const bf16*)(ws + WS_GS), WT + WO_OUT, M_TOK, 1024, 1024, nullptr, nullptr}; pg8::StaticOrder S; S.init(M_TOK, 1024, F.G, F.bid);
                pg8::EpiF32 E{(float*)(ws + WS_Z), 1024};
                pg8::gemm_phase<pg8::EpiF32, pg8::StaticOrder, true>(llds + RING_OFF, g, S, E, F.tid);
            } else if (s == 5) {
                norm_phase(F, l, 1);
            } else if (s == 6) {
                pg8::Gemm g{(const bf16*)(ws + WS_XN), WT + WO_W1, M_TOK, FF2, 1024, nullptr, nullptr}; pg8::StaticOrder S; S.init(M_TOK, FF2, F.G, F.bid);
                pg8::EpiGlu<1> E{(bf16*)(ws + WS_G), FFH};
                pg8::gemm_phase<pg8::EpiGlu<1>, pg8::StaticOrder, true>(llds + RING_OFF, g, S, E, F.tid);
            } else if (s == 7) {
                pg8::Gemm g{(const bf16*)(ws + WS_G), WT + WO_W2, M_TOK, 1024, FFH, nullptr, nullptr}; pg8::StaticOrder S; S.init(M_TOK, 1024, F.G, F.bid);
                pg8::EpiF32 E{(float*)(ws + WS_Z), 1024};
                pg8::gemm_phase<pg8::EpiF32, pg8::StaticOrder, true>(llds + RING_OFF, g, S, E, F.tid);
            } else {
                norm_phase(F, l, 2);
                if (l == 0) convert_weights(F, 1);
            }
        }
        if (ph + 1 < ph_hi) xcd_barrier(bar);
    }
}

extern "C" void kernel_launch(void* const* d_in, const int* in_sizes, int n_in, void* d_out, int out_size, void* d_ws, size_t ws_size, hipStream_t stream) {
    static int grid = 0;
    if (grid == 0) {
        if (n_in != N_IN || out_size != (int)O_END || ws_size < WS_END) fprintf(stderr, "kernel_launch: unexpected shapes: n_in %d out %d ws %zu\n", n_in, out_size, ws_size);
        int dev = 0, cus = 0, per_cu = 0;
        if (hipGetDevice(&dev) != hipSuccess || hipDeviceGetAttribute(&cus, hipDeviceAttributeMultiprocessorCount, dev) != hipSuccess || cus <= 0) cus = 256;
        if (hipFuncSetAttribute((const void*)fwd_kernel, hipFuncAttributeMaxDynamicSharedMemorySize, LDS_BYTES) != hipSuccess) fprintf(stderr, "kernel_launch: hipFuncSetAttribute failed\n");
        if (hipOccupancyMaxActiveBlocksPerMultiprocessor(&per_cu, (const void*)fwd_kernel, NWAVES * 64, LDS_BYTES) != hipSuccess || per_cu < 1) fprintf(stderr, "kernel_launch: occupancy query reports %d workgroups per CU\n", per_cu);
        (void)hipGetLastError();
        grid = cus;
    }
    (void)hipMemsetAsync((char*)d_ws + WS_CTL, 0, CTL_ZERO_BYTES, stream);
    Args a{};
    for (int i = 0; i < N_IN; ++i) a.in[i] = (const float*)d_in[i];
    a.out = (float*)d_out; a.ws = (unsigned char*)d_ws;
#if MK_PER_PHASE
    for (int ph = 0; ph < N_PHASES; ++ph) { a.ph_lo = ph; a.ph_hi = ph + 1; hipLaunchKernelGGL(fwd_kernel, dim3(grid), dim3(NWAVES * 64), LDS_BYTES, stream, a); }
#else
    a.ph_lo = 0; a.ph_hi = N_PHASES;
    hipLaunchKernelGGL(fwd_kernel, dim3(grid), dim3(NWAVES * 64), LDS_BYTES, stream, a);
#endif
}
```

Before: 1.749 ms.

## Restructure S5 scan, split GLA into producer/consumer waves, and batch norm rows

The S5 chunk scan is rewritten as an intra-group prefix over four steps, followed by a carry pass that uses A^4 powers across groups. This shortens the serial dependency chain and the permlane traffic, and the next chunk's skip and gate values are prefetched. GLA items are now split per direction. Producer waves stage chunks into LDS while consumer waves run the MFMA recurrence, with lighter LDS-only barriers, and the work queue grows to match. The weight transpose and modulation GEMV batch their global loads into registers, and the norm phase handles two rows per wave to raise memory-level parallelism. Each of these adds register pressure and synchronisation risk.

```diff
diff --git a/kernel.hip b/kernel.hip
--- a/kernel.hip
+++ b/kernel.hip
@@ -374,8 +374,11 @@
 }
 __device__ __forceinline__ void p0_transpose_item(const float* W, int K, int N, bf16* WT, int mapk, float* scr, int item, int lane) {
     const int nblk = N / 32, kb = item / nblk, nb = item % nblk, k0 = 64 * kb, n0 = 32 * nb, d0 = map_row(mapk, n0);
-#pragma unroll 8
-    for (int i = 0; i < 32; ++i) { const int kk = 2 * i + (lane >> 5); scr[kk * 33 + (lane & 31)] = W[(size_t)(k0 + kk) * N + n0 + (lane & 31)]; }
+    float tv[32];
+#pragma unroll
+    for (int i = 0; i < 32; ++i) { const int kk = 2 * i + (lane >> 5); tv[i] = W[(size_t)(k0 + kk) * N + n0 + (lane & 31)]; }
+#pragma unroll
+    for (int i = 0; i < 32; ++i) { const int kk = 2 * i + (lane >> 5); scr[kk * 33 + (lane & 31)] = tv[i]; }
     LDS_WAIT(); asm volatile("" ::: "memory");
     const int c = lane & 7;
 #pragma unroll
@@ -411,10 +414,13 @@
     float acc[9];
 #pragma unroll
     for (int r = 0; r < 9; ++r) acc[r] = 0.f;
-#pragma unroll 8
-    for (int kk = 0; kk < 128; ++kk) { const float wv = wm[(size_t)kk * 6144]; const int k = F.wave * 128 + kk;
-#pragma unroll
-        for (int r = 0; r < 9; ++r) acc[r] += SC[r * 1024 + k] * wv; }
+    for (int k0 = 0; k0 < 128; k0 += 32) { float wv[32];
+#pragma unroll
+        for (int kk = 0; kk < 32; ++kk) wv[kk] = wm[(size_t)(k0 + kk) * 6144];
+#pragma unroll
+        for (int kk = 0; kk < 32; ++kk) { const int k = F.wave * 128 + k0 + kk;
+#pragma unroll
+            for (int r = 0; r < 9; ++r) acc[r] += SC[r * 1024 + k] * wv[kk]; } }
 #pragma unroll
     for (int r = 0; r < 9; ++r) RED[(F.wave * 9 + r) * 64 + F.lane] = acc[r];
     __syncthreads();
@@ -440,35 +446,43 @@
     const float* RAW = (const float*)(F.ws + WS_Z);
     bf16* XN = (bf16*)(F.ws + WS_XN);
     float* X = F.out + O_Y;
-    for (int row = gw; row < M_TOK; row += NGW) {
-        const int pb = path_of(row);
+    for (int rp = gw; rp < M_TOK / 2; rp += NGW) {
+        const int row = 2 * rp, pb = path_of(row);
         const float* modl = MOD + (size_t)(l * 9 + pb) * 6144;
         const float* ng = F.in[I_NORMG] + l * 4096;
-        const float* xs = (mode == 2 || l == 1) ? X + (size_t)row * DM : xin_row(F, row);
-        f32x4 xv[4];
-#pragma unroll
-        for (int j = 0; j < 4; ++j) xv[j] = ((const f32x4*)xs)[F.lane + 64 * j];
+        f32x4 xv[2][4];
+#pragma unroll
+        for (int q = 0; q < 2; ++q) { const float* xs = (mode == 2 || l == 1) ? X + (size_t)(row + q) * DM : xin_row(F, row + q);
+#pragma unroll
+            for (int j = 0; j < 4; ++j) xv[q][j] = ((const f32x4*)xs)[F.lane + 64 * j]; }
         if (mode >= 1) {
-            f32x4 rv[4]; float ss = 0.f;
-#pragma unroll
-            for (int j = 0; j < 4; ++j) { rv[j] = ((const f32x4*)(RAW + (size_t)row * DM))[F.lane + 64 * j]; ss += rv[j].x * rv[j].x + rv[j].y * rv[j].y + rv[j].z * rv[j].z + rv[j].w * rv[j].w; }
-            const float rstd = 1.0f / sqrtf(wave_sum(ss) * (1.0f / DM) + RMS_EPS);
+            f32x4 rv[2][4]; float ss[2] = {0.f, 0.f};
+#pragma unroll
+            for (int q = 0; q < 2; ++q)
+#pragma unroll
+                for (int j = 0; j < 4; ++j) { rv[q][j] = ((const f32x4*)(RAW + (size_t)(row + q) * DM))[F.lane + 64 * j]; ss[q] += rv[q][j].x * rv[q][j].x + rv[q][j].y * rv[q][j].y + rv[q][j].z * rv[q][j].z + rv[q][j].w * rv[q][j].w; }
             const float* gate = modl + (mode == 1 ? 2048 : 5120); const float* nga = ng + (mode == 1 ? 1024 : 3072);
-#pragma unroll
-            for (int j = 0; j < 4; ++j) { const f32x4 gv = ((const f32x4*)gate)[F.lane + 64 * j], nv = ((const f32x4*)nga)[F.lane + 64 * j]; xv[j] = xv[j] + gv * (rv[j] * rstd * nv); ((f32x4*)(X + (size_t)row * DM))[F.lane + 64 * j] = xv[j]; }
+            f32x4 gn[4];
+#pragma unroll
+            for (int j = 0; j < 4; ++j) gn[j] = ((const f32x4*)gate)[F.lane + 64 * j] * ((const f32x4*)nga)[F.lane + 64 * j];
+            const float r0 = 1.0f / sqrtf(wave_sum(ss[0]) * (1.0f / DM) + RMS_EPS), r1 = 1.0f / sqrtf(wave_sum(ss[1]) * (1.0f / DM) + RMS_EPS);
+#pragma unroll
+            for (int j = 0; j < 4; ++j) { xv[0][j] = xv[0][j] + gn[j] * (rv[0][j] * r0); xv[1][j] = xv[1][j] + gn[j] * (rv[1][j] * r1);
+                ((f32x4*)(X + (size_t)row * DM))[F.lane + 64 * j] = xv[0][j]; ((f32x4*)(X + (size_t)(row + 1) * DM))[F.lane + 64 * j] = xv[1][j]; }
         }
         if (mode == 2 && l == 1) continue;
         const int ln = mode == 2 ? l + 1 : l;
         const float* modn = MOD + (size_t)(ln * 9 + pb) * 6144;
         const float* ngb = F.in[I_NORMG] + ln * 4096 + (mode == 1 ? 2048 : 0);
         const float* sc = modn + (mode == 1 ? 4096 : 1024); const float* sh = modn + (mode == 1 ? 3072 : 0);
-        float ss = 0.f;
-#pragma unroll
-        for (int j = 0; j < 4; ++j) ss += xv[j].x * xv[j].x + xv[j].y * xv[j].y + xv[j].z * xv[j].z + xv[j].w * xv[j].w;
-        const float rstd = 1.0f / sqrtf(wave_sum(ss) * (1.0f / DM) + RMS_EPS);
-#pragma unroll
-        for (int j = 0; j < 4; ++j) { const f32x4 nv = ((const f32x4*)ngb)[F.lane + 64 * j], sv = ((const f32x4*)sc)[F.lane + 64 * j], hv = ((const f32x4*)sh)[F.lane + 64 * j];
-            const f32x4 o = xv[j] * rstd * nv * (sv + 1.0f) + hv; v2u w; w.x = pk2(o.x, o.y); w.y = pk2(o.z, o.w); ((v2u*)(XN + (size_t)row * DM))[F.lane + 64 * j] = w; }
+        float s0 = 0.f, s1 = 0.f;
+#pragma unroll
+        for (int j = 0; j < 4; ++j) { s0 += xv[0][j].x * xv[0][j].x + xv[0][j].y * xv[0][j].y + xv[0][j].z * xv[0][j].z + xv[0][j].w * xv[0][j].w; s1 += xv[1][j].x * xv[1][j].x + xv[1][j].y * xv[1][j].y + xv[1][j].z * xv[1][j].z + xv[1][j].w * xv[1][j].w; }
+        const float q0 = 1.0f / sqrtf(wave_sum(s0) * (1.0f / DM) + RMS_EPS), q1 = 1.0f / sqrtf(wave_sum(s1) * (1.0f / DM) + RMS_EPS);
+#pragma unroll
+        for (int j = 0; j < 4; ++j) { const f32x4 nv = ((const f32x4*)ngb)[F.lane + 64 * j] * (((const f32x4*)sc)[F.lane + 64 * j] + 1.0f), hv = ((const f32x4*)sh)[F.lane + 64 * j];
+            const f32x4 o0 = xv[0][j] * q0 * nv + hv, o1 = xv[1][j] * q1 * nv + hv; v2u w0, w1; w0.x = pk2(o0.x, o0.y); w0.y = pk2(o0.z, o0.w); w1.x = pk2(o1.x, o1.y); w1.y = pk2(o1.z, o1.w);
+            ((v2u*)(XN + (size_t)row * DM))[F.lane + 64 * j] = w0; ((v2u*)(XN + (size_t)(row + 1) * DM))[F.lane + 64 * j] = w1; }
     }
 }
 
@@ -480,6 +494,7 @@
 typedef __bf16 bf16pair_t __attribute__((ext_vector_type(2)));
 #define DOT2(a, b, c) __builtin_amdgcn_fdot2_f32_bf16(__builtin_bit_cast(bf16pair_t, (unsigned)(a)), __builtin_bit_cast(bf16pair_t, (unsigned)(b)), (c), false)
 __device__ __forceinline__ unsigned cvtpk(float lo, float hi) { unsigned r; asm("v_cvt_pk_bf16_f32 %0, %1, %2" : "=v"(r) : "v"(lo), "v"(hi)); return r; }
+__device__ __forceinline__ void lds_barrier() { asm volatile("s_waitcnt lgkmcnt(0)\n\ts_barrier" ::: "memory"); }
 __device__ __forceinline__ int crow(int r, int hh) { return (r & 3) + 8 * (r >> 2) + 4 * hh; }
 __device__ __forceinline__ bf16x8 acc_frag(const f32x16& a, int s) {
     v4u w; w.x = cvtpk(a[8 * s + 0], a[8 * s + 1]); w.y = cvtpk(a[8 * s + 2], a[8 * s + 3]); w.z = cvtpk(a[8 * s + 4], a[8 * s + 5]); w.w = cvtpk(a[8 * s + 6], a[8 * s + 7]);
@@ -488,7 +503,7 @@
 __device__ __forceinline__ bf16x8 cat4(bf16x4 a, bf16x4 b) { return __builtin_shufflevector(a, b, 0, 1, 2, 3, 4, 5, 6, 7); }
 
 typedef float f32x4m __attribute__((ext_vector_type(4)));
-constexpr int S5_HS = 272, S5_WB = 33 * S5_HS;
+constexpr int S5_HS = 272, S5_WB = 32 * S5_HS;
 __device__ __forceinline__ float gelu_fast(float x) { const float u = 0.7978845608028654f * (x + 0.044715f * x * x * x); const float e = __expf(2.0f * u); return 0.5f * x * (2.0f - 2.0f / (1.0f + e)); }
 __device__ __forceinline__ void s5_item(const Frame& F, int l, int item) {
     const int w = F.wave, lane = F.lane, hh = lane >> 5, c31 = lane & 31, l15 = lane & 15, l4 = lane >> 4, pair = item * 4 + (w >> 1), d = w & 1;
@@ -520,30 +535,47 @@
         v4u wc_; wc_.x = cvtpk(cr[0], -ci[0]); wc_.y = cvtpk(cr[1], -ci[1]); wc_.z = cvtpk(cr[2], -ci[2]); wc_.w = cvtpk(cr[3], -ci[3]);
         cfr[kk] = __builtin_bit_cast(bf16x8, wc_);
     }
+    float a2r[2], a2i[2], a3r[2], a3i[2], a4r[2], a4i[2];
+#pragma unroll
+    for (int q = 0; q < 2; ++q) { a2r[q] = ar[q] * ar[q] - ai[q] * ai[q]; a2i[q] = 2.0f * ar[q] * ai[q]; a3r[q] = a2r[q] * ar[q] - a2i[q] * ai[q]; a3i[q] = a2r[q] * ai[q] + a2i[q] * ar[q]; a4r[q] = a2r[q] * a2r[q] - a2i[q] * a2i[q]; a4i[q] = 2.0f * a2r[q] * a2i[q]; }
     const float dsk = F.in[I_S5D][l * 512 + g * 16 + l15];
     asm volatile("" ::: "memory");
     const f32x16 zero16 = {0.f, 0.f, 0.f, 0.f, 0.f, 0.f, 0.f, 0.f, 0.f, 0.f, 0.f, 0.f, 0.f, 0.f, 0.f, 0.f};
     bf16x8 unext = *(const bf16x8*)(Z + (size_t)(row0 + (d ? L - 1 - c31 : c31)) * ZP + g * 16 + 8 * hh);
-    for (int c0 = 0; c0 < nch; ++c0) {
-        int c = c0; asm volatile("" : "+s"(c));
+    unsigned pv[8], uv[8];
+#pragma unroll
+    for (int k = 0; k < 8; ++k) { pv[k] = 0u; uv[k] = 0u; }
+    for (int c = 0; c < nch; ++c) {
         const bf16x8 uf = unext;
         if (c + 1 < nch) { const int tau = 32 * (c + 1) + c31; unext = *(const bf16x8*)(Z + (size_t)(row0 + (d ? L - 1 - tau : tau)) * ZP + g * 16 + 8 * hh); }
-        const f32x16 bur0 = MFMA32(uf, bfr[0], zero16), bur1 = MFMA32(uf, bfr[1], zero16), bui0 = MFMA32(uf, bfr[2], zero16), bui1 = MFMA32(uf, bfr[3], zero16);
-#pragma unroll
-        for (int g8 = 0; g8 < 8; ++g8) {
-            float r0 = hr[0], i0 = hi[0], r1 = hr[1], i1 = hi[1];
-            unsigned char* hrow = (hh == (g8 & 1)) ? Hb + (4 * g8) * S5_HS : Hb + 32 * S5_HS - 0 * S5_HS;
-            const int rstep = (hh == (g8 & 1)) ? S5_HS : 0;
-#pragma unroll
-            for (int i = 0; i < 4; ++i) { const int r = 4 * (g8 >> 1) + i;
-                const float n0 = ar[0] * r0 - ai[0] * i0 + bur0[r], m0 = ar[0] * i0 + ai[0] * r0 + bui0[r]; r0 = n0; i0 = m0;
-                const float n1 = ar[1] * r1 - ai[1] * i1 + bur1[r], m1 = ar[1] * i1 + ai[1] * r1 + bui1[r]; r1 = n1; i1 = m1;
-                *(unsigned*)(hrow + i * rstep + c31 * 4) = cvtpk(r0, i0); *(unsigned*)(hrow + i * rstep + (32 + c31) * 4) = cvtpk(r1, i1); }
-            { auto t = __builtin_amdgcn_permlane32_swap(__float_as_uint(r0), __float_as_uint(r0), false, false); hr[0] = __uint_as_float(t[g8 & 1]); }
-            { auto t = __builtin_amdgcn_permlane32_swap(__float_as_uint(i0), __float_as_uint(i0), false, false); hi[0] = __uint_as_float(t[g8 & 1]); }
-            { auto t = __builtin_amdgcn_permlane32_swap(__float_as_uint(r1), __float_as_uint(r1), false, false); hr[1] = __uint_as_float(t[g8 & 1]); }
-            { auto t = __builtin_amdgcn_permlane32_swap(__float_as_uint(i1), __float_as_uint(i1), false, false); hi[1] = __uint_as_float(t[g8 & 1]); }
-        }
+        asm volatile("" ::: "memory");
+        f32x16 bur0 = MFMA32(uf, bfr[0], zero16), bur1 = MFMA32(uf, bfr[1], zero16), bui0 = MFMA32(uf, bfr[2], zero16), bui1 = MFMA32(uf, bfr[3], zero16);
+#pragma unroll
+        for (int G = 0; G < 4; ++G)
+#pragma unroll
+            for (int i = 1; i < 4; ++i) { const int r = 4 * G + i;
+                { const float pr = bur0[r - 1], pi = bui0[r - 1]; bur0[r] += ar[0] * pr - ai[0] * pi; bui0[r] += ar[0] * pi + ai[0] * pr; }
+                { const float pr = bur1[r - 1], pi = bui1[r - 1]; bur1[r] += ar[1] * pr - ai[1] * pi; bui1[r] += ar[1] * pi + ai[1] * pr; } }
+        float cnr0[4] = {0.f, 0.f, 0.f, 0.f}, cni0[4] = {0.f, 0.f, 0.f, 0.f}, cnr1[4] = {0.f, 0.f, 0.f, 0.f}, cni1[4] = {0.f, 0.f, 0.f, 0.f};
+        float cr0 = hr[0], ci0 = hi[0], cr1 = hr[1], ci1 = hi[1];
+#pragma unroll
+        for (int g8 = 0; g8 < 8; ++g8) { const int G = g8 >> 1, r3 = 4 * G + 3; const bool own = hh == (g8 & 1);
+            cnr0[G] = own ? cr0 : cnr0[G]; cni0[G] = own ? ci0 : cni0[G]; cnr1[G] = own ? cr1 : cnr1[G]; cni1[G] = own ? ci1 : cni1[G];
+            const float n0 = a4r[0] * cr0 - a4i[0] * ci0 + bur0[r3], m0 = a4r[0] * ci0 + a4i[0] * cr0 + bui0[r3];
+            const float n1 = a4r[1] * cr1 - a4i[1] * ci1 + bur1[r3], m1 = a4r[1] * ci1 + a4i[1] * cr1 + bui1[r3];
+            { auto t = __builtin_amdgcn_permlane32_swap(__float_as_uint(n0), __float_as_uint(n0), false, false); cr0 = __uint_as_float(t[g8 & 1]); }
+            { auto t = __builtin_amdgcn_permlane32_swap(__float_as_uint(m0), __float_as_uint(m0), false, false); ci0 = __uint_as_float(t[g8 & 1]); }
+            { auto t = __builtin_amdgcn_permlane32_swap(__float_as_uint(n1), __float_as_uint(n1), false, false); cr1 = __uint_as_float(t[g8 & 1]); }
+            { auto t = __builtin_amdgcn_permlane32_swap(__float_as_uint(m1), __float_as_uint(m1), false, false); ci1 = __uint_as_float(t[g8 & 1]); } }
+        hr[0] = cr0; hi[0] = ci0; hr[1] = cr1; hi[1] = ci1;
+#pragma unroll
+        for (int r = 0; r < 16; ++r) { const int G = r >> 2, i = r & 3; unsigned char* hrow = Hb + crow(r, hh) * S5_HS;
+            const float p0r = i == 0 ? ar[0] : (i == 1 ? a2r[0] : (i == 2 ? a3r[0] : a4r[0])), p0i = i == 0 ? ai[0] : (i == 1 ? a2i[0] : (i == 2 ? a3i[0] : a4i[0]));
+            const float p1r = i == 0 ? ar[1] : (i == 1 ? a2r[1] : (i == 2 ? a3r[1] : a4r[1])), p1i = i == 0 ? ai[1] : (i == 1 ? a2i[1] : (i == 2 ? a3i[1] : a4i[1]));
+            const float h0r = bur0[r] + p0r * cnr0[G] - p0i * cni0[G], h0i = bui0[r] + p0r * cni0[G] + p0i * cnr0[G];
+            const float h1r = bur1[r] + p1r * cnr1[G] - p1i * cni1[G], h1i = bui1[r] + p1r * cni1[G] + p1i * cnr1[G];
+            *(unsigned*)(hrow + c31 * 4) = cvtpk(h0r, h0i); *(unsigned*)(hrow + (32 + c31) * 4) = cvtpk(h1r, h1i); }
+        asm volatile("" ::: "memory");
         f32x4m y0 = {0.f, 0.f, 0.f, 0.f}, y1 = {0.f, 0.f, 0.f, 0.f};
 #pragma unroll
         for (int kk = 0; kk < 4; ++kk) {
@@ -556,9 +588,17 @@
 #pragma unroll
             for (int r = 0; r < 4; ++r) { const int tau = 32 * c + 16 * mt + 4 * l4 + r, t = d ? L - 1 - tau : tau; const size_t row = (size_t)(row0 + t);
                 bf16* sp = SS + row * 512 + g * 16 + l15; float y = mt ? y1[r] : y0[r];
-                if (fin) y = gelu_fast(y + bf2f(*sp) + dsk * bf2f(Z[row * ZP + g * 16 + l15]));
+                if (fin) y = gelu_fast(y + bf2f((bf16)pv[4 * mt + r]) + dsk * bf2f((bf16)uv[4 * mt + r]));
                 *sp = (bf16)f2bf(y); }
         if (c == (nch >> 1) - 1) __syncthreads();
+        if (c + 1 >= (nch >> 1) && c + 1 < nch) {
+#pragma unroll
+            for (int mt = 0; mt < 2; ++mt)
+#pragma unroll
+                for (int r = 0; r < 4; ++r) { const int tau = 32 * (c + 1) + 16 * mt + 4 * l4 + r, t = d ? L - 1 - tau : tau; const size_t row = (size_t)(row0 + t);
+                    pv[4 * mt + r] = SS[row * 512 + g * 16 + l15]; uv[4 * mt + r] = Z[row * ZP + g * 16 + l15]; }
+        }
+        asm volatile("" ::: "memory");
     }
     if (!lat && hh == 0) {
 #pragma unroll
@@ -566,44 +606,38 @@
     }
     __syncthreads();
 }
-constexpr int GL_VS = 36, GL_QT = 0, GL_KT = 4608, GL_KTT = 9216, GL_VT = 14336, GL_EB = 24576, GL_BUF = 24832, GL_LR = 2 * GL_BUF, GL_DIR = 2 * GL_BUF + 8192;
-static_assert(2 * GL_DIR <= RING_BYTES, "GLA LDS");
+constexpr int GL_VS = 36, GL_QT = 0, GL_KT = 4608, GL_KTT = 9216, GL_VT = 14336, GL_EB = 24576, GL_BUF = 24832, GL_LR = 2 * GL_BUF, GL_DIR = 2 * GL_BUF + 2 * 8192;
+static_assert(GL_DIR <= RING_BYTES, "GLA LDS");
 __device__ __forceinline__ void gla_item(const Frame& F, int l, int item) {
-    const bool lat = item < 32; const int ii = lat ? item : item - 32, b = ii >> 2, h = ii & 3;
+    const bool lat = item < 64; const int ii = lat ? item : item - 64, b = ii >> 3, h = (ii >> 1) & 3, d = ii & 1;
     const int L = lat ? L_LAT : L_CTX, row0 = lat ? M_CTX + b * L_LAT : b * L_CTX, nch = L >> 5;
-    const int d = F.wave >> 2, sl = F.wave & 3, lane = F.lane, hh = lane >> 5, c31 = lane & 31;
+    const bool prod = F.wave >= 4;
+    const int sl = F.wave & 3, lane = F.lane, hh = lane >> 5, c31 = lane & 31;
     const bf16* Z = (const bf16*)(F.ws + WS_Z); bf16* GS = (bf16*)(F.ws + WS_GS);
-    unsigned char* ldd = F.lds + d * GL_DIR;
-    const int dka = sl * 16 + (lane & 15), tg = lane >> 4;
-    unsigned wgp[8];
-#pragma unroll
-    for (int r = 0; r < 8; ++r) wgp[r] = cvtpk(F.in[I_WGK][((size_t)((l * 2 + d) * 16 + 2 * r)) * 256 + h * 64 + dka], F.in[I_WGK][((size_t)((l * 2 + d) * 16 + 2 * r + 1)) * 256 + h * 64 + dka]);
-    const float bg = F.in[I_BGK][(l * 2 + d) * 256 + h * 64 + dka];
-    const int dt = sl * 64 + lane;
-    f32x16 S0, S1;
-#pragma unroll
-    for (int r = 0; r < 16; ++r) {
-        const size_t sb = ((size_t)((((b * 2 + l) * 2 + d) * 4 + h) * 64)) * 128 + sl * 32 + c31;
-        const float* sp = F.in[I_SGLA] + (lat ? sb : (size_t)0); const float lm = lat ? 1.f : 0.f;
-        S0[r] = sp[(size_t)crow(r, hh) * 128] * lm; S1[r] = sp[(size_t)(32 + crow(r, hh)) * 128] * lm; }
-    asm volatile("" ::: "memory");
+    unsigned char* ldd = F.lds;
+    if (prod) {
+        const int dka = sl * 16 + (lane & 15), tg = lane >> 4, dt = sl * 64 + lane;
+        unsigned wgp[8];
+#pragma unroll
+        for (int r = 0; r < 8; ++r) wgp[r] = cvtpk(F.in[I_WGK][((size_t)((l * 2 + d) * 16 + 2 * r)) * 256 + h * 64 + dka], F.in[I_WGK][((size_t)((l * 2 + d) * 16 + 2 * r + 1)) * 256 + h * 64 + dka]);
+        const float bg = F.in[I_BGK][(l * 2 + d) * 256 + h * 64 + dka];
 #define GLA_LR_LOAD(kb, r0_, r1_) do { const int tau = 256 * (kb) + dt, t = d ? L - 1 - tau : tau; const bf16* zr = Z + (size_t)(row0 + t) * ZP + 2816 + d * 16; r0_ = *(const v4u*)zr; r1_ = *(const v4u*)(zr + 8); } while (0)
-#define GLA_LR_WRITE(r0_, r1_) do { *(v4u*)(ldd + GL_LR + dt * 32) = r0_; *(v4u*)(ldd + GL_LR + dt * 32 + 16) = r1_; } while (0)
+#define GLA_LR_WRITE(kb, r0_, r1_) do { unsigned char* lp_ = ldd + GL_LR + ((kb) & 1) * 8192 + dt * 32; *(v4u*)lp_ = r0_; *(v4u*)(lp_ + 16) = r1_; } while (0)
 #define GLA_IN_LOAD(c, qk_, vv_) do { \
         _Pragma("unroll") for (int e = 0; e < 8; ++e) { const int tau = 32 * (c) + 8 * tg + e, t = d ? L - 1 - tau : tau; const bf16* zr = Z + (size_t)(row0 + t) * ZP; \
-            qk_[e] = (unsigned)zr[512 + h * 64 + dka] | ((unsigned)zr[768 + h * 64 + dka] << 16); } \
+            qk_[e] = (unsigned)zr[512 + h * 64 + dka]; qk_[8 + e] = (unsigned)zr[768 + h * 64 + dka]; } \
         _Pragma("unroll") for (int k2 = 0; k2 < 2; ++k2) { const int rho = (lane & 15) + 16 * k2, sg = (lane >> 4) + 4 * sl, tau = 32 * (c) + rho, t = d ? L - 1 - tau : tau; \
             vv_[k2] = *(const v4u*)(Z + (size_t)(row0 + t) * ZP + 1024 + h * 128 + sg * 8); } } while (0)
-#define GLA_STEP_A(c, qk_, vv_) do { unsigned char* bufp = ldd + ((c) & 1) * GL_BUF; \
+#define GLA_STEP_A(c, qk_, vv_) do { unsigned char* bufp = ldd + ((c) & 1) * GL_BUF; const unsigned char* lrb = ldd + GL_LR + (((c) >> 3) & 1) * 8192; \
         float gk[8]; \
-        _Pragma("unroll") for (int e = 0; e < 8; ++e) { const unsigned char* lrp = ldd + GL_LR + (32 * ((c) & 7) + 8 * tg + e) * 32; const v4u a0 = *(const v4u*)lrp, a1 = *(const v4u*)(lrp + 16); \
+        _Pragma("unroll") for (int e = 0; e < 8; ++e) { const unsigned char* lrp = lrb + (32 * ((c) & 7) + 8 * tg + e) * 32; const v4u a0 = *(const v4u*)lrp, a1 = *(const v4u*)(lrp + 16); \
             float x = DOT2(a0.x, wgp[0], bg); x = DOT2(a0.y, wgp[1], x); x = DOT2(a0.z, wgp[2], x); x = DOT2(a0.w, wgp[3], x); x = DOT2(a1.x, wgp[4], x); x = DOT2(a1.y, wgp[5], x); x = DOT2(a1.z, wgp[6], x); x = DOT2(a1.w, wgp[7], x); \
             gk[e] = (fminf(x, 0.f) - __logf(1.0f + __expf(-fabsf(x)))) * 0.0625f; } \
         _Pragma("unroll") for (int e = 1; e < 8; ++e) gk[e] += gk[e - 1]; \
         { const float tot = gk[7]; float p1 = __shfl_up(tot, 16), p2 = __shfl_up(tot, 32), p3 = __shfl_up(tot, 48); const float pre = (tg >= 1 ? p1 : 0.f) + (tg >= 2 ? p2 : 0.f) + (tg >= 3 ? p3 : 0.f); \
           _Pragma("unroll") for (int e = 0; e < 8; ++e) gk[e] += pre; } \
         unsigned kt8[4]; \
-        _Pragma("unroll") for (int e = 0; e < 8; ++e) { const int rho = 8 * tg + e; const float ep = __expf(gk[e]), em = __builtin_amdgcn_rcpf(ep); const float qv = bflo(qk_[e]) * ep, kv = bfhi(qk_[e]) * em; \
+        _Pragma("unroll") for (int e = 0; e < 8; ++e) { const int rho = 8 * tg + e; const float ep = __expf(gk[e]), em = __builtin_amdgcn_rcpf(ep); const float qv = bflo(qk_[e]) * ep, kv = bflo(qk_[8 + e]) * em; \
             const unsigned pq = cvtpk(qv, kv); ((bf16*)(bufp + GL_QT))[rho * 72 + dka] = (bf16)(pq & 0xffff); ((bf16*)(bufp + GL_KT))[rho * 72 + dka] = (bf16)(pq >> 16); \
             if (e & 1) kt8[e >> 1] |= pq & 0xffff0000u; else kt8[e >> 1] = pq >> 16; } \
         *(v4u*)(bufp + GL_KTT + dka * 80 + tg * 16) = (v4u){kt8[0], kt8[1], kt8[2], kt8[3]}; \
@@ -611,54 +645,72 @@
         _Pragma("unroll") for (int k2 = 0; k2 < 2; ++k2) { const int rho = (lane & 15) + 16 * k2, sg = (lane >> 4) + 4 * sl; const v4u vv = vv_[k2]; bf16* vt = (bf16*)(bufp + GL_VT) + (sg * 8) * GL_VS + rho; \
             vt[0] = (bf16)(vv.x & 0xffff); vt[GL_VS] = (bf16)(vv.x >> 16); vt[2 * GL_VS] = (bf16)(vv.y & 0xffff); vt[3 * GL_VS] = (bf16)(vv.y >> 16); vt[4 * GL_VS] = (bf16)(vv.z & 0xffff); vt[5 * GL_VS] = (bf16)(vv.z >> 16); vt[6 * GL_VS] = (bf16)(vv.w & 0xffff); vt[7 * GL_VS] = (bf16)(vv.w >> 16); } \
     } while (0)
-    unsigned qk[8]; v4u vv2[2]; v4u lr0 = {0u, 0u, 0u, 0u}, lr1 = lr0;
-    { int cz = 0; asm volatile("" : "+s"(cz)); GLA_LR_LOAD(cz, lr0, lr1); GLA_LR_WRITE(lr0, lr1); GLA_IN_LOAD(cz, qk, vv2); __syncthreads(); GLA_STEP_A(cz, qk, vv2); }
-    __syncthreads();
-    for (int c0 = 0; c0 < nch; ++c0) {
-        int c = c0; asm volatile("" : "+s"(c));
-        const bool more = c + 1 < nch;
-        if (more) GLA_IN_LOAD(c + 1, qk, vv2);
-        if (more && ((c + 1) & 7) == 7 && c + 2 < nch) GLA_LR_LOAD((c + 2) >> 3, lr0, lr1);
-        const unsigned char* bufp = ldd + (c & 1) * GL_BUF;
-        const bf16* QT = (const bf16*)(bufp + GL_QT); const bf16* KT = (const bf16*)(bufp + GL_KT); const bf16* KTT = (const bf16*)(bufp + GL_KTT); const bf16* VT = (const bf16*)(bufp + GL_VT); const float* EB = (const float*)(bufp + GL_EB);
-        f32x16 at = {0.f, 0.f, 0.f, 0.f, 0.f, 0.f, 0.f, 0.f, 0.f, 0.f, 0.f, 0.f, 0.f, 0.f, 0.f, 0.f};
-#pragma unroll
-        for (int s = 0; s < 4; ++s) at = MFMA32(*(const bf16x8*)(KT + c31 * 72 + 16 * s + 8 * hh), *(const bf16x8*)(QT + c31 * 72 + 16 * s + 8 * hh), at);
-#pragma unroll
-        for (int r = 0; r < 16; ++r) if (crow(r, hh) > c31) at[r] = 0.f;
-        f32x16 o = {0.f, 0.f, 0.f, 0.f, 0.f, 0.f, 0.f, 0.f, 0.f, 0.f, 0.f, 0.f, 0.f, 0.f, 0.f, 0.f};
-#pragma unroll
-        for (int s = 0; s < 2; ++s) {
-            o = MFMA32(cat4(*(const bf16x4*)(QT + c31 * 72 + 16 * s + 4 * hh), *(const bf16x4*)(QT + c31 * 72 + 16 * s + 8 + 4 * hh)), acc_frag(S0, s), o);
-            o = MFMA32(cat4(*(const bf16x4*)(QT + c31 * 72 + 32 + 16 * s + 4 * hh), *(const bf16x4*)(QT + c31 * 72 + 32 + 16 * s + 8 + 4 * hh)), acc_frag(S1, s), o);
-        }
-        const bf16* vtr = VT + (sl * 32 + c31) * GL_VS;
-#pragma unroll
-        for (int s = 0; s < 2; ++s) o = MFMA32(acc_frag(at, s), cat4(*(const bf16x4*)(vtr + 16 * s + 4 * hh), *(const bf16x4*)(vtr + 16 * s + 8 + 4 * hh)), o);
-#pragma unroll
-        for (int r = 0; r < 16; r += 2) { const unsigned po = cvtpk(o[r], o[r + 1]); const int tau = 32 * c + crow(r, hh), t = d ? L - 1 - tau : tau, t1 = d ? t - 1 : t + 1;
-            bf16* gp = GS + (size_t)d * M_TOK * 512 + h * 128 + sl * 32 + c31; gp[(size_t)(row0 + t) * 512] = (bf16)(po & 0xffff); gp[(size_t)(row0 + t1) * 512] = (bf16)(po >> 16); }
-#pragma unroll
-        for (int s = 0; s < 2; ++s) { const bf16x8 vb = cat4(*(const bf16x4*)(vtr + 16 * s + 8 * hh), *(const bf16x4*)(vtr + 16 * s + 8 * hh + 4));
-            S0 = MFMA32(*(const bf16x8*)(KTT + c31 * 40 + 16 * s + 8 * hh), vb, S0); S1 = MFMA32(*(const bf16x8*)(KTT + (32 + c31) * 40 + 16 * s + 8 * hh), vb, S1); }
-#pragma unroll
-        for (int g4 = 0; g4 < 4; ++g4) { const f32x4 e0 = *(const f32x4*)(EB + 8 * g4 + 4 * hh), e1 = *(const f32x4*)(EB + 32 + 8 * g4 + 4 * hh);
-#pragma unroll
-            for (int i = 0; i < 4; ++i) { S0[4 * g4 + i] *= e0[i]; S1[4 * g4 + i] *= e1[i]; } }
-        if (more) {
-            if (((c + 1) & 7) == 0) { GLA_LR_WRITE(lr0, lr1); __syncthreads(); }
-            GLA_STEP_A(c + 1, qk, vv2);
-        }
-        __syncthreads();
-    }
+        unsigned qk[4][16]; v4u vv2[4][2]; v4u lr0, lr1;
+        { int cz = 0; asm volatile("" : "+s"(cz)); GLA_LR_LOAD(cz, lr0, lr1); GLA_LR_WRITE(cz, lr0, lr1);
+          GLA_IN_LOAD(cz, qk[0], vv2[0]); GLA_IN_LOAD(cz + 1, qk[1], vv2[1]); GLA_IN_LOAD(cz + 2, qk[2], vv2[2]); GLA_IN_LOAD(cz + 3, qk[3], vv2[3]);
+          lds_barrier(); GLA_STEP_A(cz, qk[0], vv2[0]); GLA_IN_LOAD(cz + 4, qk[0], vv2[0]); }
+        lds_barrier();
+#define GLA_PROD_BLOCK(blk, LAST) do { _Pragma("unroll") for (int u = 0; u < 8; ++u) { const int c = 8 * (blk) + u; \
+            if (!(LAST) || u < 7) { \
+                if (!(LAST) && u == 4) GLA_LR_LOAD((blk) + 1, lr0, lr1); \
+                if (!(LAST) && u == 5) GLA_LR_WRITE((blk) + 1, lr0, lr1); \
+                GLA_STEP_A(c + 1, qk[(u + 1) & 3], vv2[(u + 1) & 3]); \
+                if (!(LAST) || u < 3) GLA_IN_LOAD(c + 5, qk[(u + 1) & 3], vv2[(u + 1) & 3]); \
+                asm volatile("" ::: "memory"); \
+            } \
+            lds_barrier(); } } while (0)
+        const int nblk = nch >> 3;
+        for (int b0 = 0; b0 + 1 < nblk; ++b0) { int blk = b0; asm volatile("" : "+s"(blk)); GLA_PROD_BLOCK(blk, false); }
+        { int blk = nblk - 1; asm volatile("" : "+s"(blk)); GLA_PROD_BLOCK(blk, true); }
+#undef GLA_PROD_BLOCK
 #undef GLA_STEP_A
 #undef GLA_IN_LOAD
 #undef GLA_LR_LOAD
 #undef GLA_LR_WRITE
-    if (!lat) {
-#pragma unroll
-        for (int r = 0; r < 16; ++r) { float* so = F.out + O_GLA + ((size_t)((((b * 2 + l) * 2 + d) * 4 + h) * 64)) * 128 + sl * 32 + c31;
-            so[(size_t)crow(r, hh) * 128] = S0[r]; so[(size_t)(32 + crow(r, hh)) * 128] = S1[r]; }
+    } else {
+        f32x16 S0, S1;
+#pragma unroll
+        for (int r = 0; r < 16; ++r) {
+            const size_t sb = ((size_t)((((b * 2 + l) * 2 + d) * 4 + h) * 64)) * 128 + sl * 32 + c31;
+            const float* sp = F.in[I_SGLA] + (lat ? sb : (size_t)0); const float lm = lat ? 1.f : 0.f;
+            S0[r] = sp[(size_t)crow(r, hh) * 128] * lm; S1[r] = sp[(size_t)(32 + crow(r, hh)) * 128] * lm; }
+        lds_barrier();
+        lds_barrier();
+        for (int c0 = 0; c0 < nch; ++c0) {
+            int c = c0; asm volatile("" : "+s"(c));
+            const unsigned char* bufp = ldd + (c & 1) * GL_BUF;
+            const bf16* QT = (const bf16*)(bufp + GL_QT); const bf16* KT = (const bf16*)(bufp + GL_KT); const bf16* KTT = (const bf16*)(bufp + GL_KTT); const bf16* VT = (const bf16*)(bufp + GL_VT); const float* EB = (const float*)(bufp + GL_EB);
+            f32x16 at = {0.f, 0.f, 0.f, 0.f, 0.f, 0.f, 0.f, 0.f, 0.f, 0.f, 0.f, 0.f, 0.f, 0.f, 0.f, 0.f};
+#pragma unroll
+            for (int s = 0; s < 4; ++s) at = MFMA32(*(const bf16x8*)(KT + c31 * 72 + 16 * s + 8 * hh), *(const bf16x8*)(QT + c31 * 72 + 16 * s + 8 * hh), at);
+#pragma unroll
+            for (int r = 0; r < 16; ++r) if (crow(r, hh) > c31) at[r] = 0.f;
+            f32x16 o = {0.f, 0.f, 0.f, 0.f, 0.f, 0.f, 0.f, 0.f, 0.f, 0.f, 0.f, 0.f, 0.f, 0.f, 0.f, 0.f};
+#pragma unroll
+            for (int s = 0; s < 2; ++s) {
+                o = MFMA32(cat4(*(const bf16x4*)(QT + c31 * 72 + 16 * s + 4 * hh), *(const bf16x4*)(QT + c31 * 72 + 16 * s + 8 + 4 * hh)), acc_frag(S0, s), o);
+                o = MFMA32(cat4(*(const bf16x4*)(QT + c31 * 72 + 32 + 16 * s + 4 * hh), *(const bf16x4*)(QT + c31 * 72 + 32 + 16 * s + 8 + 4 * hh)), acc_frag(S1, s), o);
+            }
+            const bf16* vtr = VT + (sl * 32 + c31) * GL_VS;
+#pragma unroll
+            for (int s = 0; s < 2; ++s) o = MFMA32(acc_frag(at, s), cat4(*(const bf16x4*)(vtr + 16 * s + 4 * hh), *(const bf16x4*)(vtr + 16 * s + 8 + 4 * hh)), o);
+#pragma unroll
+            for (int r = 0; r < 16; r += 2) { const unsigned po = cvtpk(o[r], o[r + 1]); const int tau = 32 * c + crow(r, hh), t = d ? L - 1 - tau : tau, t1 = d ? t - 1 : t + 1;
+                bf16* gp = GS + (size_t)d * M_TOK * 512 + h * 128 + sl * 32 + c31; gp[(size_t)(row0 + t) * 512] = (bf16)(po & 0xffff); gp[(size_t)(row0 + t1) * 512] = (bf16)(po >> 16); }
+#pragma unroll
+            for (int s = 0; s < 2; ++s) { const bf16x8 vb = cat4(*(const bf16x4*)(vtr + 16 * s + 8 * hh), *(const bf16x4*)(vtr + 16 * s + 8 * hh + 4));
+                S0 = MFMA32(*(const bf16x8*)(KTT + c31 * 40 + 16 * s + 8 * hh), vb, S0); S1 = MFMA32(*(const bf16x8*)(KTT + (32 + c31) * 40 + 16 * s + 8 * hh), vb, S1); }
+#pragma unroll
+            for (int g4 = 0; g4 < 4; ++g4) { const f32x4 e0 = *(const f32x4*)(EB + 8 * g4 + 4 * hh), e1 = *(const f32x4*)(EB + 32 + 8 * g4 + 4 * hh);
+#pragma unroll
+                for (int i = 0; i < 4; ++i) { S0[4 * g4 + i] *= e0[i]; S1[4 * g4 + i] *= e1[i]; } }
+            lds_barrier();
+        }
+        if (!lat) {
+#pragma unroll
+            for (int r = 0; r < 16; ++r) { float* so = F.out + O_GLA + ((size_t)((((b * 2 + l) * 2 + d) * 4 + h) * 64)) * 128 + sl * 32 + c31;
+                so[(size_t)crow(r, hh) * 128] = S0[r]; so[(size_t)(32 + crow(r, hh)) * 128] = S1[r]; }
+        }
     }
     __syncthreads();
 }
@@ -706,6 +758,7 @@
     for (int kt0 = 0; kt0 < nt; ++kt0) {
         int kt = kt0; asm volatile("" : "+s"(kt));
         v4u pre = {0u, 0u, 0u, 0u}; if (kt + 1 < nt) pre = *(const v4u*)AT_SRC(kt + 1);
+        asm volatile("" ::: "memory");
         const unsigned char* bp = F.lds + (kt & 1) * AT_BUF; const bf16* KT = (const bf16*)(bp + AT_K); const bf16* VT = (const bf16*)(bp + AT_VT);
         f32x16 sc = {0.f, 0.f, 0.f, 0.f, 0.f, 0.f, 0.f, 0.f, 0.f, 0.f, 0.f, 0.f, 0.f, 0.f, 0.f, 0.f};
 #pragma unroll
@@ -729,7 +782,7 @@
             O0 = MFMA32(cat4(*(const bf16x4*)(VT + c31 * 36 + 16 * s + 4 * hh), *(const bf16x4*)(VT + c31 * 36 + 16 * s + 8 + 4 * hh)), pf, O0);
             O1 = MFMA32(cat4(*(const bf16x4*)(VT + (32 + c31) * 36 + 16 * s + 4 * hh), *(const bf16x4*)(VT + (32 + c31) * 36 + 16 * s + 8 + 4 * hh)), pf, O1); }
         if (kt + 1 < nt) AT_WRITE(kt + 1, pre);
-        __syncthreads();
+        lds_barrier();
     }
 #undef AT_SRC
 #undef AT_WRITE
@@ -747,10 +800,10 @@
         if (F.tid == 0) *slot = __hip_atomic_fetch_add(qhead, 1u, __ATOMIC_RELAXED, __HIP_MEMORY_SCOPE_AGENT);
         __syncthreads();
         int it = __builtin_amdgcn_readfirstlane((int)*slot);
-        if (it >= 672) break;
+        if (it >= 768) break;
         int kind, idx;
-        if (it < 32) { kind = 1; idx = it; } else if (it < 96) { kind = 0; idx = it - 32; } else if (it < 352) { kind = 2; idx = it - 96; }
-        else if (it < 416) { kind = 1; idx = it - 352 + 32; } else if (it < 544) { kind = 0; idx = it - 416 + 64; } else { kind = 2; idx = it - 544 + 256; }
+        if (it < 64) { kind = 1; idx = it; } else if (it < 128) { kind = 0; idx = it - 64; } else if (it < 384) { kind = 2; idx = it - 128; }
+        else if (it < 512) { kind = 1; idx = it - 384 + 64; } else if (it < 640) { kind = 0; idx = it - 512 + 64; } else { kind = 2; idx = it - 640 + 256; }
         Frame G = F;
         { int tid = F.tid; asm volatile("" : "+v"(tid)); asm volatile("" : "+s"(idx)); G.tid = tid; G.lane = tid & 63; G.wave = __builtin_amdgcn_readfirstlane(tid >> 6); }
         if (kind == 0) s5_item(G, l, idx);
```

Result: faster. 1.635 ms (-6.6%).
